# Kernel optimization log

Hardware: AMD Instinct MI355X
Metric: run time of the kernel (lower is better)

## Reference

```python
"""One inference step of a 1-layer hybrid streaming encoder (Griffin-style parallel branches).

Layer (per layer l < DEPTH):
  xn = RMSNorm(x)
  [x_rnn | x_pool | gate_logits] = xn @ w_in        (one combined input projection)
  branch A: causal depthwise conv (width 4) -> RG-LRU (block-diagonal gates, per-token scan)
  branch B: multi-scale causal trailing-mean pooling (windows 2,4,8,16 on 4 channel groups),
            minus the token, per-group linear map, per-channel scale
  merged = sigmoid(g_A) * (A @ w_br_lru) + sigmoid(g_B) * (B @ w_br_pool)
  x = x + merged @ w_out
  x = x + ConvFFN(RMSNorm(x))    (up-projection -> causal depthwise conv width 3 -> GeGLU -> down)
final RMSNorm.

Inputs:
  x_prompt (BATCH, SEQ, D_MODEL)           first SEQ frames of new streams (positions 0..SEQ-1)
  x_sample (DEC_BATCH, DEC_SEQ, D_MODEL)   next frames of running streams (positions PAST_LEN..)
  state_lru_h    (DEPTH, DEC_BATCH, D_RNN)                 RG-LRU hidden state
  state_lru_conv (DEPTH, DEC_BATCH, LRU_CONV-1, D_RNN)     last 3 RG-LRU conv input rows
  state_pool     (DEPTH, DEC_BATCH, POOL_HIST, D_POOL)     last 15 pooling input rows
  state_ffn_conv (DEPTH, DEC_BATCH, FFN_CONV-1, 2*D_FF)    last 2 up-projected FFN rows
  followed by the weights (leading DEPTH axis per layer, norm_final shared).
Output tuple:
  (y_prompt (BATCH, SEQ, D_MODEL), y_sample (DEC_BATCH, DEC_SEQ, D_MODEL),
   new_lru_h_prompt (DEPTH, BATCH, D_RNN), new_lru_conv_prompt (DEPTH, BATCH, 3, D_RNN),
   new_pool_prompt (DEPTH, BATCH, 15, D_POOL), new_ffn_conv_prompt (DEPTH, BATCH, 2, 2*D_FF),
   new_lru_h_sample (DEPTH, DEC_BATCH, D_RNN), new_lru_conv_sample (DEPTH, DEC_BATCH, 3, D_RNN),
   new_pool_sample (DEPTH, DEC_BATCH, 15, D_POOL), new_ffn_conv_sample (DEPTH, DEC_BATCH, 2, 2*D_FF))
"""
import jax, jax.numpy as jnp
from jax import lax

D_MODEL = 1024
BATCH = 8
SEQ = 4096
DEPTH = 1
DEC_BATCH = 16
DEC_SEQ = 16
PAST_LEN = 2048

D_RNN = D_MODEL
N_LRU_BLOCKS = 16
LRU_BLOCK = D_RNN // N_LRU_BLOCKS
LRU_CONV = 4
LRU_C = 8.0
D_POOL = D_MODEL
POOL_WINDOWS = (2, 4, 8, 16)
N_POOL_GROUPS = len(POOL_WINDOWS)
POOL_GROUP = D_POOL // N_POOL_GROUPS
POOL_HIST = max(POOL_WINDOWS) - 1
N_BRANCH = 2
D_IN = D_RNN + D_POOL + N_BRANCH * D_MODEL
D_FF = 3 * D_MODEL
FFN_CONV = 3
EPS = 1e-6


def rmsnorm(x, g):
    xf = x.astype(jnp.float32)
    y = xf * lax.rsqrt(jnp.mean(xf * xf, axis=-1, keepdims=True) + EPS)
    return (y * g.astype(jnp.float32)).astype(x.dtype)


def causal_dwconv(x, prev, w, b):
    width = w.shape[0]
    t_len = x.shape[1]
    buf = jnp.concatenate([prev.astype(x.dtype), x], axis=1)
    y = buf[:, 0:t_len] * w[0]
    for k in range(1, width):
        y = y + buf[:, k:k + t_len] * w[k]
    return y + b, buf[:, -(width - 1):]


def rg_lru(u, h0, w_a, b_a, w_x, b_x, lam):
    bsz, t_len, _ = u.shape
    ub = u.reshape(bsz, t_len, N_LRU_BLOCKS, LRU_BLOCK)
    r = jax.nn.sigmoid(jnp.einsum('btnc,ncd->btnd', ub, w_a).reshape(bsz, t_len, D_RNN) + b_a)
    i = jax.nn.sigmoid(jnp.einsum('btnc,ncd->btnd', ub, w_x).reshape(bsz, t_len, D_RNN) + b_x)
    log_a = (-LRU_C * r.astype(jnp.float32)) * jax.nn.softplus(-lam.astype(jnp.float32))
    a = jnp.exp(log_a)
    mult = jnp.sqrt(-jnp.expm1(2.0 * log_a))
    b = mult * (i * u).astype(jnp.float32)
    b = b.at[:, 0].add(a[:, 0] * h0.astype(jnp.float32))

    def combine(left, right):
        a1, b1 = left
        a2, b2 = right
        return a1 * a2, a2 * b1 + b2

    _, h = lax.associative_scan(combine, (a, b), axis=1)
    return h.astype(u.dtype), h[:, -1]


def multiscale_pool(p, prev, offset, w_pool, scale):
    bsz, t_len, _ = p.shape
    buf = jnp.concatenate([prev.astype(p.dtype), p], axis=1)
    buf_f = buf.astype(jnp.float32)
    cs = jnp.concatenate([jnp.zeros((bsz, 1, D_POOL), jnp.float32), jnp.cumsum(buf_f, axis=1)], axis=1)
    end = cs[:, POOL_HIST + 1:]
    pos = offset + jnp.arange(t_len)
    outs = []
    for g, w in enumerate(POOL_WINDOWS):
        sl = slice(g * POOL_GROUP, (g + 1) * POOL_GROUP)
        start = POOL_HIST + 1 - w
        s = end[..., sl] - cs[:, start:start + t_len, sl]
        cnt = jnp.minimum(pos + 1, w).astype(jnp.float32)[None, :, None]
        outs.append(s / cnt)
    pooled = (jnp.concatenate(outs, axis=-1) - p.astype(jnp.float32)).astype(p.dtype)
    pooled = pooled.reshape(bsz, t_len, N_POOL_GROUPS, POOL_GROUP)
    y = jnp.einsum('btgc,gcd->btgd', pooled, w_pool).reshape(bsz, t_len, D_POOL) * scale
    return y, buf[:, -POOL_HIST:]


def conv_ffn(xn, prev, w_up, w_conv, b_conv, w_down):
    h = xn @ w_up
    h, new_buf = causal_dwconv(h, prev, w_conv, b_conv)
    g, v = h[..., :D_FF], h[..., D_FF:]
    return (jax.nn.gelu(g) * v) @ w_down, new_buf


def trunk_layer(x, h0, lru_buf, pool_buf, ffn_buf, offset,
                norm_mix, w_in, conv_lru_w, conv_lru_b, w_ra, b_ra, w_ix, b_ix, lru_lambda,
                w_pool, pool_scale, w_br_lru, w_br_pool, w_out,
                norm_ffn, w_up, conv_ffn_w, conv_ffn_b, w_down):
    bsz, t_len, _ = x.shape
    xn = rmsnorm(x, norm_mix)
    z = xn @ w_in
    x_rnn = z[..., :D_RNN]
    x_pool = z[..., D_RNN:D_RNN + D_POOL]
    gate_logits = z[..., D_RNN + D_POOL:].reshape(bsz, t_len, N_BRANCH, D_MODEL)
    u, new_lru_buf = causal_dwconv(x_rnn, lru_buf, conv_lru_w, conv_lru_b)
    h, h_last = rg_lru(u, h0, w_ra, b_ra, w_ix, b_ix, lru_lambda)
    pp, new_pool_buf = multiscale_pool(x_pool, pool_buf, offset, w_pool, pool_scale)
    gates = jax.nn.sigmoid(gate_logits)
    merged = gates[:, :, 0] * (h @ w_br_lru) + gates[:, :, 1] * (pp @ w_br_pool)
    x = x + merged @ w_out
    f, new_ffn_buf = conv_ffn(rmsnorm(x, norm_ffn), ffn_buf, w_up, conv_ffn_w, conv_ffn_b, w_down)
    x = x + f
    return x, h_last, new_lru_buf, new_pool_buf, new_ffn_buf


def run_stack(x, st_h, st_lru, st_pool, st_ffn, offset, layer_w, norm_final):
    hs, lrus, pools, ffns = [], [], [], []
    for l in range(DEPTH):
        x, h_last, lb, pb, fb = trunk_layer(x, st_h[l], st_lru[l], st_pool[l], st_ffn[l], offset,
                                           *[w[l] for w in layer_w])
        hs.append(h_last)
        lrus.append(lb)
        pools.append(pb)
        ffns.append(fb)
    return (rmsnorm(x, norm_final), jnp.stack(hs), jnp.stack(lrus), jnp.stack(pools), jnp.stack(ffns))


def setup_inputs(seed: int = 0) -> dict:
    key = jax.random.key(seed)
    ks = jax.random.split(key, 32)

    def nrm(k, shape, scale):
        return jax.random.normal(k, shape, jnp.float32) * scale

    u_lam = jax.random.uniform(ks[12], (DEPTH, D_RNN), jnp.float32, 0.9, 0.999)
    return {
        'x_prompt': nrm(ks[0], (BATCH, SEQ, D_MODEL), 1.0),
        'x_sample': nrm(ks[1], (DEC_BATCH, DEC_SEQ, D_MODEL), 1.0),
        'state_lru_h': nrm(ks[2], (DEPTH, DEC_BATCH, D_RNN), 0.5),
        'state_lru_conv': nrm(ks[3], (DEPTH, DEC_BATCH, LRU_CONV - 1, D_RNN), 1.0),
        'state_pool': nrm(ks[4], (DEPTH, DEC_BATCH, POOL_HIST, D_POOL), 1.0),
        'state_ffn_conv': nrm(ks[5], (DEPTH, DEC_BATCH, FFN_CONV - 1, 2 * D_FF), 1.0),
        'norm_mix': 1.0 + nrm(ks[6], (DEPTH, D_MODEL), 0.02),
        'w_in': nrm(ks[7], (DEPTH, D_MODEL, D_IN), D_MODEL ** -0.5),
        'conv_lru_w': nrm(ks[8], (DEPTH, LRU_CONV, D_RNN), 0.5),
        'conv_lru_b': nrm(ks[9], (DEPTH, D_RNN), 0.02),
        'w_ra': nrm(ks[10], (DEPTH, N_LRU_BLOCKS, LRU_BLOCK, LRU_BLOCK), LRU_BLOCK ** -0.5),
        'b_ra': nrm(ks[11], (DEPTH, D_RNN), 0.02),
        'w_ix': nrm(ks[13], (DEPTH, N_LRU_BLOCKS, LRU_BLOCK, LRU_BLOCK), LRU_BLOCK ** -0.5),
        'b_ix': nrm(ks[14], (DEPTH, D_RNN), 0.02),
        'lru_lambda': jnp.log(u_lam) - jnp.log1p(-u_lam),
        'w_pool': nrm(ks[15], (DEPTH, N_POOL_GROUPS, POOL_GROUP, POOL_GROUP), POOL_GROUP ** -0.5),
        'pool_scale': 1.0 + nrm(ks[16], (DEPTH, D_POOL), 0.02),
        'w_br_lru': nrm(ks[17], (DEPTH, D_RNN, D_MODEL), D_RNN ** -0.5),
        'w_br_pool': nrm(ks[18], (DEPTH, D_POOL, D_MODEL), D_POOL ** -0.5),
        'w_out': nrm(ks[19], (DEPTH, D_MODEL, D_MODEL), D_MODEL ** -0.5),
        'norm_ffn': 1.0 + nrm(ks[20], (DEPTH, D_MODEL), 0.02),
        'w_up': nrm(ks[21], (DEPTH, D_MODEL, 2 * D_FF), D_MODEL ** -0.5),
        'conv_ffn_w': nrm(ks[22], (DEPTH, FFN_CONV, 2 * D_FF), 0.5),
        'conv_ffn_b': nrm(ks[23], (DEPTH, 2 * D_FF), 0.02),
        'w_down': nrm(ks[24], (DEPTH, D_FF, D_MODEL), D_FF ** -0.5),
        'norm_final': 1.0 + nrm(ks[25], (D_MODEL,), 0.02),
    }


def reference(x_prompt, x_sample, state_lru_h, state_lru_conv, state_pool, state_ffn_conv,
              norm_mix, w_in, conv_lru_w, conv_lru_b, w_ra, b_ra, w_ix, b_ix, lru_lambda,
              w_pool, pool_scale, w_br_lru, w_br_pool, w_out,
              norm_ffn, w_up, conv_ffn_w, conv_ffn_b, w_down, norm_final):
    layer_w = (norm_mix, w_in, conv_lru_w, conv_lru_b, w_ra, b_ra, w_ix, b_ix, lru_lambda,
               w_pool, pool_scale, w_br_lru, w_br_pool, w_out,
               norm_ffn, w_up, conv_ffn_w, conv_ffn_b, w_down)
    dt = x_prompt.dtype
    p_h0 = jnp.zeros((DEPTH, BATCH, D_RNN), jnp.float32)
    p_lru0 = jnp.zeros((DEPTH, BATCH, LRU_CONV - 1, D_RNN), dt)
    p_pool0 = jnp.zeros((DEPTH, BATCH, POOL_HIST, D_POOL), dt)
    p_ffn0 = jnp.zeros((DEPTH, BATCH, FFN_CONV - 1, 2 * D_FF), dt)
    y_prompt, p_h, p_lru, p_pool, p_ffn = run_stack(x_prompt, p_h0, p_lru0, p_pool0, p_ffn0, 0,
                                                    layer_w, norm_final)
    y_sample, s_h, s_lru, s_pool, s_ffn = run_stack(x_sample, state_lru_h, state_lru_conv, state_pool,
                                                    state_ffn_conv, PAST_LEN, layer_w, norm_final)
    return (y_prompt, y_sample, p_h, p_lru, p_pool, p_ffn, s_h, s_lru, s_pool, s_ffn)
```

## Files before the change

### kernel.hip

```cpp
#include <hip/hip_runtime.h>
#include <cstdio>
#include <cstdint>
#define MK_ONE_LAUNCH 1
namespace pg8 {
#define PG8_LAS __attribute__((address_space(3)))
typedef unsigned short bf16_t;
typedef short bf16x8 __attribute__((ext_vector_type(8)));
typedef float f32x4 __attribute__((ext_vector_type(4)));
typedef unsigned u32x4 __attribute__((ext_vector_type(4)));
typedef unsigned u32x2 __attribute__((ext_vector_type(2)));
constexpr int BM = 256, BK = 64, HALF = 128, HTB = HALF * BK * 2  , STAGE_BYTES = 8 * HTB, NXCD = 8, WGM = 8;

__host__ __device__ __forceinline__ int lds_byte(int r, int c) { const int st = (r >> 4) * 2 + (c >> 5), rr = r & 15, cc = c & 31, ob = rr * 64 + cc * 2; return st * 1024 + (ob ^ (((ob >> 9) & 1) << 5)); }
__host__ __device__ __forceinline__ void stage_rc(int b, int& R, int& C) { const int st = b / 1024, sb = b % 1024, swz = sb ^ (((sb >> 9) & 1) << 5); R = (st >> 1) * 16 + swz / 64; C = (st & 1) * 32 + (swz % 64) / 2; }
__host__ __device__ __forceinline__ int perm32(int rho) { const int n = rho >> 4, i = rho & 15; return 8 * (i >> 2) + 4 * n + (i & 3); }
__host__ __device__ __forceinline__ int amap_row(int R) { return 128 * (R >> 6) + 8 * (R & 15) + ((R >> 4) & 3); }

struct Unit { int pm, pn; };
struct Gemm { const bf16_t* A; const bf16_t* Bt; int K, lda, ldb; };

struct StaticOrder {
    int nM, nN, nwg, G, c;
    __host__ __device__ void init(int M, int N, int G_, int c_) { nM = M / BM; nN = N / BM; nwg = nM * nN; G = G_; c = c_; }
    __host__ __device__ bool next(int i, Unit& u) const {
        const long L = (long)i * G + c; if (L >= nwg) return false;
        int wgid = (int)L; { const int q = nwg / NXCD, r = nwg % NXCD, xcd = wgid % NXCD, off = wgid / NXCD; wgid = (xcd < r ? xcd * (q + 1) : r * (q + 1) + (xcd - r) * q) + off; }
        const int nig = WGM * nN, gid = wgid / nig, fm = gid * WGM, gsz = (nM - fm) < WGM ? (nM - fm) : WGM;
        u.pm = fm + ((wgid % nig) % gsz); u.pn = (wgid % nig) / gsz; return true;
    }
    __device__ __forceinline__ void a_ready(const Unit&) const {}
    __device__ __forceinline__ void done(const Unit&) const {}
};
struct StripOrder {
    int pm0, pn, cnt;
    __device__ __forceinline__ bool next(int i, Unit& u) const { if (i >= cnt) return false; u.pm = pm0 + i; u.pn = pn; return true; }
    __device__ __forceinline__ void a_ready(const Unit&) const {}
    __device__ __forceinline__ void done(const Unit&) const {}
};

__device__ __forceinline__ unsigned cvt_pk_bf16(float lo, float hi) { unsigned r; asm volatile("v_cvt_pk_bf16_f32 %0, %1, %2" : "=v"(r) : "v"(lo), "v"(hi)); return r; }

template <class Epi, class Sched, bool ALIGN_EPI = false, bool SP2 = false>
__device__ __forceinline__ void gemm_phase(PG8_LAS unsigned char* lds, const Gemm g, const Sched& S, const Epi& E) {
    const int tid = threadIdx.x, wid = __builtin_amdgcn_readfirstlane(tid >> 6), lane = tid & 63, wr = wid >> 2, wc = wid & 3, fr = lane & 15, fq = lane >> 4;
    const int K = g.K, nt = K / BK;
    unsigned voffA[2], voffB[2];
#pragma unroll
    for (int i = 0; i < 2; ++i) { int R, C; stage_rc(tid * 16 + i * 8192, R, C); const int Rb = Epi::PERM ? ((R & ~31) + perm32(R & 31)) : R; const int Ra = Epi::AMAP ? amap_row(R) : R;
        voffA[i] = (unsigned)(Ra * g.lda + C) * 2u; voffB[i] = (unsigned)(Rb * g.ldb + C) * 2u; }
    const size_t kstep = (size_t)(BK * 2);
    const size_t hstepA = Epi::AMAP ? (size_t)4 * g.lda * 2 : (size_t)HALF * g.lda * 2;
    const size_t hstepB = (size_t)HALF * g.ldb * 2;
    const size_t tstepA = (size_t)BM * g.lda * 2, tstepB = (size_t)BM * g.ldb * 2;
    const unsigned ldsw = (unsigned)wid * 1024u;
    const int aoff = lds_byte(wr * 64 + fr, fq * 8), boff = lds_byte(wc * 32 + fr, fq * 8);
#define PG8_SA(b, h) (((b) * 2 + (h)) * HTB)
#define PG8_SB(b, h) ((4 + (b) * 2 + (h)) * HTB)
#define PG8_STAGE(bufoff, gbase, voff) do { _Pragma("unroll") for (int _i = 0; _i < 2; ++_i) \
        __builtin_amdgcn_global_load_lds((const unsigned*)((const char*)(gbase) + (voff)[_i]), (PG8_LAS unsigned*)(lds + (bufoff) + ldsw + _i * 8192), 16, 0, 0); } while (0)
#define PG8_LDA(dst, b, h) do { _Pragma("unroll") for (int m = 0; m < 4; ++m) _Pragma("unroll") for (int k = 0; k < 2; ++k) dst[m][k] = *(const PG8_LAS bf16x8*)(lds + PG8_SA(b, h) + aoff + m * 2048 + k * 1024); } while (0)
#define PG8_LDB(dst, b, h) do { _Pragma("unroll") for (int n = 0; n < 2; ++n) _Pragma("unroll") for (int k = 0; k < 2; ++k) dst[n][k] = *(const PG8_LAS bf16x8*)(lds + PG8_SB(b, h) + boff + n * 2048 + k * 1024); } while (0)
#define PG8_MMA(ai, bj, At, Bt) do { __builtin_amdgcn_s_setprio(1); _Pragma("unroll") for (int m = 0; m < 4; ++m) _Pragma("unroll") for (int n = 0; n < 2; ++n) _Pragma("unroll") for (int k = 0; k < 2; ++k) \
        acc[ai][bj][m][n] = __builtin_amdgcn_mfma_f32_16x16x32_bf16(Bt[n][k], At[m][k], acc[ai][bj][m][n], 0, 0, 0); __builtin_amdgcn_s_setprio(0); } while (0)
#define PG8_WAIT_V(n) asm volatile("s_waitcnt vmcnt(" #n ")" ::: "memory")
#define PG8_WAIT_L(n) asm volatile("s_waitcnt lgkmcnt(" #n ")" ::: "memory")
#define PG8_BAR __builtin_amdgcn_s_barrier()
#define PG8_SCHED __builtin_amdgcn_sched_barrier(0)
    Unit cur, nxt; int ui = 0;
    if (!S.next(0, cur)) return;
    f32x4 acc[2][2][4][2];
#pragma unroll
    for (int a = 0; a < 2; ++a)
#pragma unroll
        for (int b = 0; b < 2; ++b)
#pragma unroll
            for (int m = 0; m < 4; ++m)
#pragma unroll
                for (int n = 0; n < 2; ++n) acc[a][b][m][n] = (f32x4){0.f, 0.f, 0.f, 0.f};
    bf16x8 At[4][2], B0[2][2], B1[2][2];
    const char* cA = (const char*)g.A + (size_t)cur.pm * tstepA; const char* cB = (const char*)g.Bt + (size_t)cur.pn * tstepB;
    S.a_ready(cur);
    if constexpr (SP2) {
        PG8_STAGE(PG8_SB(0, 0), cB, voffB); PG8_STAGE(PG8_SB(0, 1), cB + hstepB, voffB); PG8_STAGE(PG8_SA(0, 0), cA, voffA); PG8_STAGE(PG8_SA(0, 1), cA + hstepA, voffA);
        if (wr == 1) PG8_BAR;
        PG8_WAIT_V(2); PG8_BAR;
        PG8_STAGE(PG8_SB(1, 0), cB + kstep, voffB); PG8_STAGE(PG8_SA(1, 0), cA + kstep, voffA); PG8_STAGE(PG8_SB(1, 1), cB + hstepB + kstep, voffB);
        PG8_WAIT_V(6); PG8_BAR;
    } else {
        PG8_STAGE(PG8_SB(0, 0), cB, voffB); PG8_STAGE(PG8_SA(0, 0), cA, voffA); PG8_STAGE(PG8_SB(0, 1), cB + hstepB, voffB); PG8_STAGE(PG8_SA(0, 1), cA + hstepA, voffA);
        if (wr == 1) PG8_BAR;
        PG8_WAIT_V(4); PG8_BAR;
        PG8_STAGE(PG8_SB(1, 0), cB + kstep, voffB); PG8_STAGE(PG8_SA(1, 0), cA + kstep, voffA); PG8_STAGE(PG8_SB(1, 1), cB + hstepB + kstep, voffB);
        PG8_WAIT_V(6); PG8_BAR;
    }
    for (;;) {
        const bool has_next = S.next(ui + 1, nxt);
        const char* nA = has_next ? (const char*)g.A + (size_t)nxt.pm * tstepA : cA; const char* nB = has_next ? (const char*)g.Bt + (size_t)nxt.pn * tstepB : cB;
        for (int t = 0; t < nt; t += 2) {
            const bool last = (t == nt - 2);
            const char* a1 = cA + (size_t)(t + 1) * kstep;
            const char* a2 = last ? nA : cA + (size_t)(t + 2) * kstep; const char* b2 = last ? nB : cB + (size_t)(t + 2) * kstep;
            const char* a3 = a2 + kstep; const char* b3 = b2 + kstep;
            if (last && has_next) S.a_ready(nxt);
            if constexpr (Epi::MID) { if (t == (nt >> 1)) {
                if (wr == 0) PG8_BAR; E.template mid<2, 2>(acc, cur, 0, 0, wr, wc, fr, fq); if (wr == 1) PG8_BAR; } }
            if constexpr (SP2) {
            PG8_LDB(B0, 0, 0); PG8_LDB(B1, 0, 1); PG8_SCHED; PG8_LDA(At, 0, 0); PG8_STAGE(PG8_SA(1, 1), a1 + hstepA, voffA);
            PG8_WAIT_V(8); PG8_WAIT_L(0); PG8_BAR; PG8_MMA(0, 0, At, B0); PG8_MMA(0, 1, At, B1); PG8_BAR; PG8_SCHED;
            PG8_LDA(At, 0, 1); PG8_STAGE(PG8_SB(0, 0), b2, voffB); PG8_STAGE(PG8_SB(0, 1), b2 + hstepB, voffB); PG8_STAGE(PG8_SA(0, 0), a2, voffA);
            PG8_WAIT_V(8); PG8_WAIT_L(0); PG8_BAR; PG8_MMA(1, 0, At, B0); PG8_MMA(1, 1, At, B1); PG8_BAR; PG8_SCHED;
            PG8_LDB(B0, 1, 0); PG8_LDB(B1, 1, 1); PG8_SCHED; PG8_LDA(At, 1, 0); PG8_STAGE(PG8_SA(0, 1), a2 + hstepA, voffA);
            PG8_WAIT_V(8); PG8_WAIT_L(0); PG8_BAR; PG8_MMA(0, 0, At, B0); PG8_MMA(0, 1, At, B1); PG8_BAR; PG8_SCHED;
            PG8_LDA(At, 1, 1); PG8_STAGE(PG8_SB(1, 0), b3, voffB); PG8_STAGE(PG8_SB(1, 1), b3 + hstepB, voffB); PG8_STAGE(PG8_SA(1, 0), a3, voffA);
            PG8_WAIT_V(8); PG8_WAIT_L(0); PG8_BAR; PG8_MMA(1, 0, At, B0); PG8_MMA(1, 1, At, B1); PG8_BAR; PG8_SCHED;
            } else {
            PG8_LDB(B0, 0, 0); PG8_SCHED; PG8_LDA(At, 0, 0); PG8_STAGE(PG8_SA(1, 1), a1 + hstepA, voffA);
            PG8_WAIT_L(8); PG8_BAR; PG8_WAIT_L(0); PG8_MMA(0, 0, At, B0); PG8_BAR; PG8_SCHED;
            PG8_LDB(B1, 0, 1); PG8_STAGE(PG8_SB(0, 0), b2, voffB);
            PG8_BAR; PG8_WAIT_L(0); PG8_MMA(0, 1, At, B1); PG8_BAR;
            PG8_LDA(At, 0, 1); PG8_STAGE(PG8_SA(0, 0), a2, voffA);
            PG8_BAR; PG8_WAIT_L(0); PG8_MMA(1, 0, At, B0); PG8_BAR; PG8_SCHED;
            PG8_STAGE(PG8_SB(0, 1), b2 + hstepB, voffB);
            PG8_WAIT_V(6); PG8_BAR; PG8_MMA(1, 1, At, B1); PG8_BAR;
            PG8_LDB(B0, 1, 0); PG8_SCHED; PG8_LDA(At, 1, 0); PG8_STAGE(PG8_SA(0, 1), a2 + hstepA, voffA);
            PG8_WAIT_L(8); PG8_BAR; PG8_WAIT_L(0); PG8_MMA(0, 0, At, B0); PG8_BAR; PG8_SCHED;
            PG8_LDB(B1, 1, 1); PG8_STAGE(PG8_SB(1, 0), b3, voffB);
            PG8_BAR; PG8_WAIT_L(0); PG8_MMA(0, 1, At, B1); PG8_BAR;
            PG8_LDA(At, 1, 1); PG8_STAGE(PG8_SA(1, 0), a3, voffA);
            PG8_BAR; PG8_WAIT_L(0); PG8_MMA(1, 0, At, B0); PG8_BAR; PG8_SCHED;
            PG8_STAGE(PG8_SB(1, 1), b3 + hstepB, voffB);
            PG8_WAIT_V(6); PG8_BAR; PG8_MMA(1, 1, At, B1); PG8_BAR;
            }
        }
        if constexpr (ALIGN_EPI) { if (wr == 0) PG8_BAR; }
        E.template run<2, 2>(acc, cur, 0, 0, wr, wc, fr, fq); S.done(cur);
        if (!has_next) break;
#pragma unroll
        for (int a = 0; a < 2; ++a)
#pragma unroll
            for (int b = 0; b < 2; ++b)
#pragma unroll
                for (int m = 0; m < 4; ++m)
#pragma unroll
                    for (int n = 0; n < 2; ++n) acc[a][b][m][n] = (f32x4){0.f, 0.f, 0.f, 0.f};
        cur = nxt; cA = nA; cB = nB; ++ui;
        if constexpr (ALIGN_EPI) { if (wr == 1) PG8_BAR; }
    }
    PG8_WAIT_V(0);
    if constexpr (!ALIGN_EPI) { if (wr == 0) PG8_BAR; }
    PG8_BAR;
#undef PG8_SA
#undef PG8_SB
#undef PG8_STAGE
#undef PG8_LDA
#undef PG8_LDB
#undef PG8_MMA
#undef PG8_WAIT_V
#undef PG8_WAIT_L
#undef PG8_BAR
#undef PG8_SCHED
}

template <int NB, class Epi>
__device__ __forceinline__ void sub_gemm(PG8_LAS unsigned char* lds, const Gemm g, int pm, int pn, int ai0, int bj0, const Epi& E) {
    int tid_ = threadIdx.x; asm volatile("" : "+v"(tid_));
    const int tid = tid_, wid = __builtin_amdgcn_readfirstlane(tid >> 6), lane = tid & 63, wr = wid >> 2, wc = wid & 3, fr = lane & 15, fq = lane >> 4;
    const int nt = g.K / BK;
    unsigned voffA[2], voffB[2];
#pragma unroll
    for (int i = 0; i < 2; ++i) { int R, C; stage_rc(tid * 16 + i * 8192, R, C); const int Rb = Epi::PERM ? ((R & ~31) + perm32(R & 31)) : R;
        voffA[i] = (unsigned)(R * g.lda + C) * 2u; voffB[i] = (unsigned)(Rb * g.ldb + C) * 2u; }
    const size_t kstep = (size_t)(BK * 2), hstepB = (size_t)HALF * g.ldb * 2;
    const unsigned ldsw = (unsigned)wid * 1024u;
    const int aoff = lds_byte(wr * 64 + fr, fq * 8), boff = lds_byte(wc * 32 + fr, fq * 8);
    const char* cA = (const char*)g.A + ((size_t)pm * BM + (size_t)ai0 * HALF) * g.lda * 2; const char* cB = (const char*)g.Bt + ((size_t)pn * BM + (size_t)bj0 * HALF) * g.ldb * 2;
    constexpr int NBUF = (NB == 1) ? 4 : 2, LPT = 2 * (1 + NB);
#define SG_BUF(b, j) ((b) * (1 + NB) * HTB + (j) * HTB)
#define SG_STAGE(bufoff, gbase, voff) do { _Pragma("unroll") for (int _i = 0; _i < 2; ++_i) \
        __builtin_amdgcn_global_load_lds((const unsigned*)((const char*)(gbase) + (voff)[_i]), (PG8_LAS unsigned*)(lds + (bufoff) + ldsw + _i * 8192), 16, 0, 0); } while (0)
#define SG_STAGE_TILE(t_) do { const int b_ = (t_) % NBUF; SG_STAGE(SG_BUF(b_, 0), cA + (size_t)(t_) * kstep, voffA); \
        _Pragma("unroll") for (int j = 0; j < NB; ++j) SG_STAGE(SG_BUF(b_, 1 + j), cB + j * hstepB + (size_t)(t_) * kstep, voffB); } while (0)
    f32x4 acc[1][NB][4][2];
#pragma unroll
    for (int b = 0; b < NB; ++b)
#pragma unroll
        for (int m = 0; m < 4; ++m)
#pragma unroll
            for (int n = 0; n < 2; ++n) acc[0][b][m][n] = (f32x4){0.f, 0.f, 0.f, 0.f};
#pragma unroll
    for (int t = 0; t < NBUF - 1; ++t) SG_STAGE_TILE(t);
#pragma unroll 1
    for (int t = 0; t < nt; ++t) {
        const int cur = t % NBUF;
        if constexpr (Epi::MID) { if (t == (nt >> 1)) E.template mid<1, NB>(acc, Unit{pm, pn}, ai0 * HALF, bj0 * HALF, wr, wc, fr, fq); }
        if (t + NBUF - 1 < nt) { SG_STAGE_TILE(t + NBUF - 1); asm volatile("s_waitcnt vmcnt(%0)" :: "n"((NBUF - 1) * LPT) : "memory"); }
        else if (NBUF >= 3 && t + 2 < nt) asm volatile("s_waitcnt vmcnt(%0)" :: "n"(NBUF >= 3 ? 2 * LPT : 0) : "memory");
        else if (NBUF >= 2 && t + 1 < nt) asm volatile("s_waitcnt vmcnt(%0)" :: "n"(LPT) : "memory");
        else asm volatile("s_waitcnt vmcnt(0)" ::: "memory");
        __builtin_amdgcn_s_barrier();
        bf16x8 At[4][2], Bf[NB][2][2];
#pragma unroll
        for (int m = 0; m < 4; ++m)
#pragma unroll
            for (int k = 0; k < 2; ++k) At[m][k] = *(const PG8_LAS bf16x8*)(lds + SG_BUF(cur, 0) + aoff + m * 2048 + k * 1024);
#pragma unroll
        for (int j = 0; j < NB; ++j)
#pragma unroll
            for (int n = 0; n < 2; ++n)
#pragma unroll
                for (int k = 0; k < 2; ++k) Bf[j][n][k] = *(const PG8_LAS bf16x8*)(lds + SG_BUF(cur, 1 + j) + boff + n * 2048 + k * 1024);
        asm volatile("s_waitcnt lgkmcnt(0)" ::: "memory"); __builtin_amdgcn_sched_barrier(0);
#pragma unroll
        for (int j = 0; j < NB; ++j)
#pragma unroll
            for (int m = 0; m < 4; ++m)
#pragma unroll
                for (int n = 0; n < 2; ++n)
#pragma unroll
                    for (int k = 0; k < 2; ++k) acc[0][j][m][n] = __builtin_amdgcn_mfma_f32_16x16x32_bf16(Bf[j][n][k], At[m][k], acc[0][j][m][n], 0, 0, 0);
        __builtin_amdgcn_s_barrier();
    }
    E.template run<1, NB>(acc, Unit{pm, pn}, ai0 * HALF, bj0 * HALF, wr, wc, fr, fq);
#undef SG_BUF
#undef SG_STAGE
#undef SG_STAGE_TILE
}
}
constexpr int NWAVES = 8;
constexpr int DM = 1024, NBATCH = 8, SEQ = 4096, SBATCH = 16, SSEQ = 16, PAST = 2048;
constexpr int MP = NBATCH * SEQ, MS = SBATCH * SSEQ, M = MP + MS, NTILE = M / 256, STILE = MP / 256;
constexpr int DIN = 4096, DFF = 3072, DUP = 6144;
constexpr float EPS = 1e-6f;
constexpr size_t OFF_Y = 0, OFF_HP = (size_t)M * DM, OFF_LCP = OFF_HP + NBATCH * DM, OFF_PLP = OFF_LCP + NBATCH * 3 * DM, OFF_FCP = OFF_PLP + NBATCH * 15 * DM,
                 OFF_HS = OFF_FCP + NBATCH * 2 * DUP, OFF_LCS = OFF_HS + SBATCH * DM, OFF_PLS = OFF_LCS + SBATCH * 3 * DM, OFF_FCS = OFF_PLS + SBATCH * 15 * DM,
                 OUT_TOTAL = OFF_FCS + SBATCH * 2 * DUP;
constexpr size_t MiB = 1u << 20;
constexpr size_t WS_CTL = 0, CTL_ZERO_BYTES = 64 * 1024;
constexpr size_t WS_WIN = 1 * MiB, WS_WCAT = 9 * MiB, WS_WOUT = 13 * MiB, WS_WUP = 15 * MiB, WS_WDN = 27 * MiB, WS_WG = 33 * MiB;
constexpr size_t WS_SSQ = 33 * MiB + 512 * 1024, WS_SSQ2 = 37 * MiB + 768 * 1024, WS_SUMM = WS_SSQ;
static_assert(WS_SSQ + (size_t)M * 128 <= WS_SSQ2 && WS_SSQ2 + (size_t)M * 128 <= 42 * MiB, "ssq map");
constexpr size_t WS_R0 = 42 * MiB, WS_R1 = 107 * MiB, WS_R2 = 236 * MiB, WS_R3 = 365 * MiB, WS_WBP = 494 * MiB, WS_WPOOL = 496 * MiB, WS_HA = 497 * MiB, WS_HB = 499 * MiB, WS_END = 501 * MiB;
static_assert((size_t)M * DM * 2 <= WS_R1 - WS_R0 && (size_t)M * 2048 * 2 <= WS_R2 - WS_R1 && (size_t)M * 2048 * 2 <= WS_R3 - WS_R2 && (size_t)M * 2048 * 2 <= WS_END - WS_R3 && (size_t)M * DFF * 2 <= WS_END - WS_R2, "ws map");
constexpr int CW_BAR = 1024, CW_PANEL = 8192;
constexpr int RING_BYTES = 131072;
constexpr int MISC_OFF = RING_BYTES, RS_OFF = RING_BYTES + 512, EDGE_START_OFF = RS_OFF + 4096, EDGE_MID_OFF = EDGE_START_OFF + 2048, EDGE_PREV_OFF = EDGE_MID_OFF + 2048;
constexpr int CWL_OFF = EDGE_PREV_OFF + 4096;
constexpr int LDS_BYTES = 155648;
static_assert(CWL_OFF + 4096 <= LDS_BYTES, "LDS map");

#define GAS __attribute__((address_space(1)))
#define LAS __attribute__((address_space(3)))
typedef unsigned short bf16;
typedef unsigned v4u __attribute__((ext_vector_type(4)));
typedef unsigned v2u __attribute__((ext_vector_type(2)));
typedef float f32x4 __attribute__((ext_vector_type(4)));
typedef short bf16x8 __attribute__((ext_vector_type(8)));
#define LDS_WAIT() asm volatile("s_waitcnt lgkmcnt(0)" ::: "memory")
#define VM_WAIT() asm volatile("s_waitcnt vmcnt(0)" ::: "memory")
__device__ __forceinline__ unsigned f2bf(float f) { unsigned u = __builtin_bit_cast(unsigned, f); return (u + 0x7fffu + ((u >> 16) & 1u)) >> 16; }
__device__ __forceinline__ unsigned pk2(float lo, float hi) { return f2bf(lo) | (f2bf(hi) << 16); }
__device__ __forceinline__ float bflo(unsigned w) { return __builtin_bit_cast(float, w << 16); }
__device__ __forceinline__ float bfhi(unsigned w) { return __builtin_bit_cast(float, w & 0xffff0000u); }
__device__ __forceinline__ float sigmoidf_fast(float x) { return __builtin_amdgcn_rcpf(1.0f + __builtin_amdgcn_exp2f(-1.4426950408889634f * x)); }
__device__ __forceinline__ float gelu_tanh(float g) { const float z = g * (1.0f + 0.044715f * g * g); return g * __builtin_amdgcn_rcpf(1.0f + __builtin_amdgcn_exp2f(-2.302208198f * z)); }
__device__ __forceinline__ float dpp_shr1(float v) { return __builtin_bit_cast(float, __builtin_amdgcn_update_dpp(__builtin_bit_cast(int, v), __builtin_bit_cast(int, v), 0x111  , 0xf, 0xf, false)); }
__device__ __forceinline__ float wave_sum(float v) {
#pragma unroll
    for (int o = 1; o < 64; o <<= 1) v += __shfl_xor(v, o);
    return v;
}

#define XB_TMO      128
#define XB_XCNT(j)  (256  + 64 * (j))
#define XB_XSUB(j)  (1280 + 64 * (j))
#define XB_XGEN(j)  (2304 + 64 * (j))
#define XB_TOP      3328
#define XB_TOPGEN   3392
#define XCD_BAR_WORDS 3456
#define XB_SPIN_CAP (1u << 20)
static_assert((CW_BAR + XCD_BAR_WORDS) <= CW_PANEL && (CW_PANEL + 32 * 132) * 4 <= (int)CTL_ZERO_BYTES, "control words inside the memset region");
__device__ __forceinline__ unsigned xb_ld(unsigned* p)              { return __hip_atomic_load(p, __ATOMIC_RELAXED, __HIP_MEMORY_SCOPE_AGENT); }
__device__ __forceinline__ unsigned xb_add(unsigned* p, unsigned v) { return __hip_atomic_fetch_add(p, v, __ATOMIC_RELAXED, __HIP_MEMORY_SCOPE_AGENT); }
__device__ __forceinline__ unsigned xb_xcc_id() { return (unsigned)__builtin_amdgcn_s_getreg((3 << 11) | 20) & 0xFu; }
#define XB_SPIN(cond, bar) do { unsigned _sp = 0; while (cond) { __builtin_amdgcn_s_sleep(1); \
    if ((++_sp & 255u) == 0u) { if (xb_ld(&(bar)[XB_TMO])) break; if (_sp > XB_SPIN_CAP) { atomicAdd(&(bar)[XB_TMO], 1u); break; } } } } while (0)
struct XcdBarrier { unsigned* bar; unsigned x; volatile LAS unsigned* st; };
__device__ __forceinline__ XcdBarrier xcd_barrier_post(unsigned* bar, volatile LAS unsigned* st) {
    XcdBarrier b; b.bar = bar; b.x = xb_xcc_id(); b.st = st;
    if (threadIdx.x == 0) (void)xb_add(&bar[XB_XCNT(b.x)], 1u);
    return b;
}
__device__ __forceinline__ void xcd_barrier_complete(unsigned* bar, unsigned x, unsigned& nloc, unsigned& nx) {
    const unsigned G = gridDim.x * gridDim.y * gridDim.z;
    unsigned sum, cnt, mine, sp = 0u;
    for (;;) {
        sum = 0u; cnt = 0u; mine = 0u;
#pragma unroll
        for (unsigned j = 0; j < 16; ++j) { const unsigned c = xb_ld(&bar[XB_XCNT(j)]); sum += c; cnt += (c > 0u) ? 1u : 0u; mine = (j == x) ? c : mine; }
        if (sum == G) break;
        __builtin_amdgcn_s_sleep(1);
        if ((++sp & 255u) == 0u) { if (xb_ld(&bar[XB_TMO])) break; if (sp > XB_SPIN_CAP) { atomicAdd(&bar[XB_TMO], 1u); break; } }
    }
    nloc = mine > 0u ? mine : 1u; nx = cnt > 0u ? cnt : 1u;
}
__device__ __forceinline__ void xcd_barrier(const XcdBarrier& b) {
    asm volatile("s_waitcnt vmcnt(0)" ::: "memory");
    __syncthreads();
    if (threadIdx.x == 0) {
        unsigned* bar = b.bar;
        __builtin_amdgcn_s_waitcnt(0);
        unsigned nloc = b.st[0], nx = b.st[1];
        if (nloc == 0u) { xcd_barrier_complete(bar, b.x, nloc, nx); b.st[0] = nloc; b.st[1] = nx; }
        const unsigned old = xb_add(&bar[XB_XSUB(b.x)], 1u);
        const unsigned gen = old / nloc;
        if (old + 1u == (gen + 1u) * nloc) {
            __builtin_amdgcn_fence(__ATOMIC_RELEASE, "agent");
            asm volatile("s_waitcnt vmcnt(0)" ::: "memory");
            const unsigned og = xb_add(&bar[XB_TOP], 1u);
            const unsigned tg = og / nx;
            if (og + 1u == (tg + 1u) * nx) xb_add(&bar[XB_TOPGEN], 1u);
            else XB_SPIN(xb_ld(&bar[XB_TOPGEN]) == tg, bar);
            __builtin_amdgcn_fence(__ATOMIC_ACQUIRE, "agent");
            xb_add(&bar[XB_XGEN(b.x)], 1u);
            asm volatile("s_waitcnt vmcnt(0)" ::: "memory");
        } else {
            XB_SPIN(xb_ld(&bar[XB_XGEN(b.x)]) == gen, bar);
            __builtin_amdgcn_fence(__ATOMIC_ACQUIRE, "agent");
            asm volatile("s_waitcnt vmcnt(0)" ::: "memory");
        }
    }
    __syncthreads();
}

struct KP {
    const float* in[26];
    float* out; unsigned char* ws;
    int ph_lo, ph_hi;
};
enum { I_XP = 0, I_XS, I_STH, I_STLC, I_STPOOL, I_STFFN, I_NMIX, I_WIN, I_CLW, I_CLB, I_WRA, I_BRA, I_WIX, I_BIX, I_LAM, I_WPOOL, I_PSCALE, I_WBRL, I_WBRP, I_WOUT, I_NFFN, I_WUP, I_CFW, I_CFB, I_WDN, I_NFIN };

using pg8::Unit;
struct EpiZ {
    static constexpr bool PERM = true, AMAP = false, MID = false;
    bf16* ZR; bf16* G;
    template <int NA, int NB> __device__ __forceinline__ void run(f32x4 (&acc)[NA][NB][4][2], const Unit& u, int rowoff, int coloff, int wr, int wc, int fr, int fq) const {
        const int row0 = u.pm * 256 + rowoff + wr * 64 + fr;
        if (u.pn < 8) {
            const int col0 = u.pn * 256 + coloff + wc * 32 + 8 * fq;
#pragma unroll
            for (int ai = 0; ai < NA; ++ai)
#pragma unroll
                for (int m = 0; m < 4; ++m) { bf16* rowp = ZR + (size_t)(row0 + ai * 128 + m * 16) * 2048 + col0;
#pragma unroll
                    for (int bj = 0; bj < NB; ++bj) { const f32x4 v0 = acc[ai][bj][m][0], v1 = acc[ai][bj][m][1];
                        v4u w; w.x = pg8::cvt_pk_bf16(v0[0], v0[1]); w.y = pg8::cvt_pk_bf16(v0[2], v0[3]); w.z = pg8::cvt_pk_bf16(v1[0], v1[1]); w.w = pg8::cvt_pk_bf16(v1[2], v1[3]);
                        *(v4u*)(rowp + bj * 128) = w; } }
        } else if constexpr (NB == 2) {
            const int col0 = (u.pn - 8) * 128 + wc * 32 + 8 * fq;
#pragma unroll
            for (int ai = 0; ai < NA; ++ai)
#pragma unroll
                for (int m = 0; m < 4; ++m) { bf16* rowp = G + (size_t)(row0 + ai * 128 + m * 16) * 2048 + col0; f32x4 r[2], b[2];
#pragma unroll
                    for (int n = 0; n < 2; ++n)
#pragma unroll
                        for (int e = 0; e < 4; ++e) { const float ea = __builtin_amdgcn_exp2f(-1.4426950408889634f * acc[ai][0][m][n][e]), eb = __builtin_amdgcn_exp2f(-1.4426950408889634f * acc[ai][1][m][n][e]);
                            b[n][e] = __builtin_amdgcn_rcpf(1.0f + eb); r[n][e] = fminf((1.0f + eb) * __builtin_amdgcn_rcpf(1.0f + ea), 3.0e38f); }
                    v4u w; w.x = pg8::cvt_pk_bf16(r[0][0], r[0][1]); w.y = pg8::cvt_pk_bf16(r[0][2], r[0][3]); w.z = pg8::cvt_pk_bf16(r[1][0], r[1][1]); w.w = pg8::cvt_pk_bf16(r[1][2], r[1][3]);
                    *(v4u*)rowp = w;
                    w.x = pg8::cvt_pk_bf16(b[0][0], b[0][1]); w.y = pg8::cvt_pk_bf16(b[0][2], b[0][3]); w.z = pg8::cvt_pk_bf16(b[1][0], b[1][1]); w.w = pg8::cvt_pk_bf16(b[1][2], b[1][3]);
                    *(v4u*)(rowp + 1024) = w; }
        }
    }
};
struct EpiBr {
    static constexpr bool PERM = true, AMAP = false, MID = true;
    const bf16* G; bf16* MG;
    template <int NA, int NB> __device__ __forceinline__ void mid(f32x4 (&acc)[NA][NB][4][2], const Unit& u, int rowoff, int coloff, int wr, int wc, int fr, int fq) const {
        int pm_ = u.pm, pn_ = u.pn; asm volatile("" : "+s"(pm_), "+s"(pn_));
        const int row0 = pm_ * 256 + rowoff + wr * 64 + fr, col0 = pn_ * 256 + coloff + wc * 32 + 8 * fq;
#pragma unroll
        for (int ai = 0; ai < NA; ++ai)
#pragma unroll
            for (int m = 0; m < 4; ++m) { const size_t row = (size_t)(row0 + ai * 128 + m * 16);
#pragma unroll
                for (int bj = 0; bj < NB; ++bj) { const int col = col0 + bj * 128;
                    const v4u ga = *(const v4u*)(G + row * 2048 + col);
                    acc[ai][bj][m][0] *= (f32x4){bflo(ga.x), bfhi(ga.x), bflo(ga.y), bfhi(ga.y)}; acc[ai][bj][m][1] *= (f32x4){bflo(ga.z), bfhi(ga.z), bflo(ga.w), bfhi(ga.w)}; } }
    }
    template <int NA, int NB> __device__ __forceinline__ void run(f32x4 (&acc)[NA][NB][4][2], const Unit& u, int rowoff, int coloff, int wr, int wc, int fr, int fq) const {
        const int row0 = u.pm * 256 + rowoff + wr * 64 + fr, col0 = u.pn * 256 + coloff + wc * 32 + 8 * fq;
#pragma unroll
        for (int ai = 0; ai < NA; ++ai)
#pragma unroll
            for (int m = 0; m < 4; ++m) { const size_t row = (size_t)(row0 + ai * 128 + m * 16);
#pragma unroll
                for (int bj = 0; bj < NB; ++bj) { const int col = col0 + bj * 128;
                    const v4u gw = *(const v4u*)(G + row * 2048 + 1024 + col);
                    const f32x4 g0 = {bflo(gw.x), bfhi(gw.x), bflo(gw.y), bfhi(gw.y)}, g1 = {bflo(gw.z), bfhi(gw.z), bflo(gw.w), bfhi(gw.w)};
                    const f32x4 v0 = acc[ai][bj][m][0] * g0, v1 = acc[ai][bj][m][1] * g1;
                    v4u w; w.x = pg8::cvt_pk_bf16(v0[0], v0[1]); w.y = pg8::cvt_pk_bf16(v0[2], v0[3]); w.z = pg8::cvt_pk_bf16(v1[0], v1[1]); w.w = pg8::cvt_pk_bf16(v1[2], v1[3]);
                    *(v4u*)(MG + row * 1024 + col) = w; } }
    }
};
template <bool DOWN> struct EpiRes {
    static constexpr bool PERM = true, AMAP = false, MID = false;
    const float* xp; const float* xs; float* Y; bf16* X1B; float* SSQ; LAS unsigned char* lx;
    template <int NA, int NB> __device__ __forceinline__ void run(f32x4 (&acc)[NA][NB][4][2], const Unit& u, int rowoff, int coloff, int wr, int wc, int fr, int fq) const {
        int pm_ = u.pm, pn_ = u.pn, fr_ = fr, fq_ = fq, wr_ = wr, wc_ = wc, tid = threadIdx.x;
        asm volatile("" : "+s"(pm_), "+s"(pn_), "+v"(fr_), "+v"(fq_), "+s"(wr_), "+s"(wc_), "+v"(tid));
        LAS float* P = (LAS float*)(lx + RS_OFF);
        const int lrow0 = rowoff + wr_ * 64 + fr_, col0 = pn_ * 256 + coloff + wc_ * 32 + 8 * fq_, bj0 = coloff >> 7;
        const float* xb = (pm_ < STILE ? xp : xs - (size_t)MP * DM);
#pragma unroll
        for (int ai = 0; ai < NA; ++ai)
#pragma unroll
            for (int m = 0; m < 4; ++m) { const int lrow = lrow0 + ai * 128 + m * 16; const size_t row = (size_t)pm_ * 256 + lrow;
#pragma unroll
                for (int bj = 0; bj < NB; ++bj) { const size_t off = row * 1024 + col0 + bj * 128; f32x4 v0, v1;
                    if (!DOWN) { v0 = acc[ai][bj][m][0] + *(const f32x4*)(xb + off); v1 = acc[ai][bj][m][1] + *(const f32x4*)(xb + off + 4); }
                    else { const v4u w = *(const v4u*)(X1B + off); v0 = acc[ai][bj][m][0] + (f32x4){bflo(w.x), bfhi(w.x), bflo(w.y), bfhi(w.y)}; v1 = acc[ai][bj][m][1] + (f32x4){bflo(w.z), bfhi(w.z), bflo(w.w), bfhi(w.w)}; }
                    float s = (v0[0] * v0[0] + v0[1] * v0[1]) + (v0[2] * v0[2] + v0[3] * v0[3]) + (v1[0] * v1[0] + v1[1] * v1[1]) + (v1[2] * v1[2] + v1[3] * v1[3]);
                    if (!DOWN) { v4u w; w.x = pg8::cvt_pk_bf16(v0[0], v0[1]); w.y = pg8::cvt_pk_bf16(v0[2], v0[3]); w.z = pg8::cvt_pk_bf16(v1[0], v1[1]); w.w = pg8::cvt_pk_bf16(v1[2], v1[3]);
                        *(v4u*)(X1B + off) = w; }
                    else { *(f32x4*)(Y + off) = v0; *(f32x4*)(Y + off + 4) = v1; }
                    s += __shfl_xor(s, 16); s += __shfl_xor(s, 32);
                    if (fq_ == 0) P[lrow * 8 + (bj0 + bj) * 4 + wc_] = s; } }
        asm volatile("s_waitcnt lgkmcnt(0)" ::: "memory"); __builtin_amdgcn_s_barrier(); asm volatile("" ::: "memory");
        if (tid < NA * 128) { const int lrow = rowoff + tid; const LAS f32x4* pp = (const LAS f32x4*)(P + lrow * 8); float* d = SSQ + ((size_t)pm_ * 256 + lrow) * 8 + pn_ * 2;
            if (NA == 2) { const f32x4 a = pp[0], b = pp[1]; d[0] = (a[0] + a[1]) + (a[2] + a[3]); d[1] = (b[0] + b[1]) + (b[2] + b[3]); }
            else { const f32x4 a = pp[bj0]; d[bj0] = (a[0] + a[1]) + (a[2] + a[3]); } }
    }
};
__device__ __forceinline__ float row_rs(const float* SSQ, size_t row) {
    const f32x4* q = (const f32x4*)(SSQ + row * 8); const f32x4 a = q[0], b = q[1];
    return 1.0f / sqrtf((((a[0] + a[1]) + (a[2] + a[3])) + ((b[0] + b[1]) + (b[2] + b[3]))) * (1.f / DM) + EPS);
}
struct EpiFinal {
    static constexpr bool PERM = true, AMAP = false, MID = false;
    float* Y; const bf16* X1B; const float* gf; float* XS; unsigned* cnt; unsigned* tmo; LAS unsigned char* lx;
    template <int NA, int NB> __device__ __forceinline__ void run(f32x4 (&acc)[NA][NB][4][2], const Unit& u, int rowoff, int coloff, int wr, int wc, int fr, int fq) const {
        LAS float* P = (LAS float*)(lx + RS_OFF); LAS float* S = P + 2048;
        int tid = threadIdx.x, pm_ = u.pm, pn_ = u.pn, fr_ = fr, fq_ = fq, wr_ = wr, wc_ = wc;
        asm volatile("" : "+v"(tid), "+s"(pm_), "+s"(pn_), "+v"(fr_), "+v"(fq_), "+s"(wr_), "+s"(wc_));
        const int wid = tid >> 6, lane = tid & 63;
        const int lrow0 = rowoff + wr_ * 64 + fr_, col0 = pn_ * 256 + coloff + wc_ * 32 + 8 * fq_, bj0 = coloff >> 7;
#pragma unroll
        for (int ai = 0; ai < NA; ++ai)
#pragma unroll
            for (int m = 0; m < 4; ++m) { const int lrow = lrow0 + ai * 128 + m * 16; const size_t row = (size_t)pm_ * 256 + lrow;
#pragma unroll
                for (int bj = 0; bj < NB; ++bj) { const size_t off = row * 1024 + col0 + bj * 128;
                    { const v4u w = *(const v4u*)(X1B + off); acc[ai][bj][m][0] += (f32x4){bflo(w.x), bfhi(w.x), bflo(w.y), bfhi(w.y)}; acc[ai][bj][m][1] += (f32x4){bflo(w.z), bfhi(w.z), bflo(w.w), bfhi(w.w)}; }
                    const f32x4 v0 = acc[ai][bj][m][0], v1 = acc[ai][bj][m][1];
                    float s = (v0[0] * v0[0] + v0[1] * v0[1]) + (v0[2] * v0[2] + v0[3] * v0[3]) + (v1[0] * v1[0] + v1[1] * v1[1]) + (v1[2] * v1[2] + v1[3] * v1[3]);
                    s += __shfl_xor(s, 16); s += __shfl_xor(s, 32);
                    if (fq_ == 0) P[lrow * 8 + (bj0 + bj) * 4 + wc_] = s; } }
        asm volatile("s_waitcnt lgkmcnt(0)" ::: "memory"); __builtin_amdgcn_s_barrier(); asm volatile("" ::: "memory");
        constexpr int RPW = (NA == 2) ? 32 : 16;
        const int nslot = (NA == 2) ? 4 : 8, slot = (NA == 2) ? pn_ : 2 * pn_ + bj0;
        const int prow = rowoff + wid * RPW + (lane & (RPW - 1));
        float* xs = XS + (size_t)pm_ * 2048;
        if (lane < RPW) { const LAS float* pp = P + prow * 8 + (NA == 2 ? 0 : bj0 * 4); float t = (pp[0] + pp[1]) + (pp[2] + pp[3]); if (NA == 2) t += (pp[4] + pp[5]) + (pp[6] + pp[7]);
            __hip_atomic_store(xs + slot * 256 + prow, t, __ATOMIC_RELAXED, __HIP_MEMORY_SCOPE_AGENT); }
        asm volatile("s_waitcnt vmcnt(0)" ::: "memory");
        unsigned* c = cnt + 32 * ((NA == 2) ? pm_ : (STILE + (rowoff >> 7)));
        if (lane == 0) __hip_atomic_fetch_add(c, 1u, __ATOMIC_RELAXED, __HIP_MEMORY_SCOPE_AGENT);
        if (wid == 0) { const unsigned want = 8u * (unsigned)nslot; unsigned sp = 0;
            while ((unsigned)__builtin_amdgcn_readfirstlane(__hip_atomic_load(c, __ATOMIC_RELAXED, __HIP_MEMORY_SCOPE_AGENT)) < want) {
                __builtin_amdgcn_s_sleep(1);
                if ((++sp & 255u) == 0u) { if (__builtin_amdgcn_readfirstlane(__hip_atomic_load(tmo, __ATOMIC_RELAXED, __HIP_MEMORY_SCOPE_AGENT)) != 0u) break; if (sp > (1u << 20)) { if (lane == 0) atomicAdd(tmo, 1u); break; } } } }
        asm volatile("s_waitcnt vmcnt(0) lgkmcnt(0)" ::: "memory"); __builtin_amdgcn_s_barrier(); asm volatile("" ::: "memory");
        if (lane < RPW) { float t = 0.f;
#pragma unroll
            for (int k = 0; k < 8; ++k) if (k < nslot) t += __hip_atomic_load(xs + k * 256 + prow, __ATOMIC_RELAXED, __HIP_MEMORY_SCOPE_AGENT);
            S[prow] = 1.0f / sqrtf(t * (1.f / DM) + EPS); }
        asm volatile("s_waitcnt lgkmcnt(0)" ::: "memory"); __builtin_amdgcn_s_barrier(); asm volatile("" ::: "memory");
        f32x4 gg[NB][2];
#pragma unroll
        for (int bj = 0; bj < NB; ++bj) { gg[bj][0] = *(const f32x4*)(gf + col0 + bj * 128); gg[bj][1] = *(const f32x4*)(gf + col0 + bj * 128 + 4); }
#pragma unroll
        for (int ai = 0; ai < NA; ++ai)
#pragma unroll
            for (int m = 0; m < 4; ++m) { const int lrow = lrow0 + ai * 128 + m * 16; const size_t row = (size_t)pm_ * 256 + lrow; const float rs = S[lrow];
#pragma unroll
                for (int bj = 0; bj < NB; ++bj) { const size_t off = row * 1024 + col0 + bj * 128;
                    *(f32x4*)(Y + off) = acc[ai][bj][m][0] * rs * gg[bj][0]; *(f32x4*)(Y + off + 4) = acc[ai][bj][m][1] * rs * gg[bj][1]; } }
    }
};
struct EpiW {
    static constexpr bool PERM = true, AMAP = false, MID = false;
    bf16* O;
    template <int NA, int NB> __device__ __forceinline__ void run(f32x4 (&acc)[NA][NB][4][2], const Unit& u, int rowoff, int coloff, int wr, int wc, int fr, int fq) const {
        const int row0 = u.pm * 256 + rowoff + wr * 64 + fr, col0 = u.pn * 256 + coloff + wc * 32 + 8 * fq;
#pragma unroll
        for (int ai = 0; ai < NA; ++ai)
#pragma unroll
            for (int m = 0; m < 4; ++m)
#pragma unroll
                for (int bj = 0; bj < NB; ++bj) { const f32x4 v0 = acc[ai][bj][m][0], v1 = acc[ai][bj][m][1];
                    v4u w; w.x = pg8::cvt_pk_bf16(v0[0], v0[1]); w.y = pg8::cvt_pk_bf16(v0[2], v0[3]); w.z = pg8::cvt_pk_bf16(v1[0], v1[1]); w.w = pg8::cvt_pk_bf16(v1[2], v1[3]);
                    *(v4u*)(O + (size_t)(row0 + ai * 128 + m * 16) * 2048 + col0 + bj * 128) = w; }
    }
};
template <bool AM> struct EpiNull {
    static constexpr bool PERM = true, AMAP = AM, MID = false;
    template <int NA, int NB> __device__ __forceinline__ void run(f32x4 (&acc)[NA][NB][4][2], const Unit&, int, int, int, int, int, int) const {
#pragma unroll
        for (int ai = 0; ai < NA; ++ai)
#pragma unroll
            for (int bj = 0; bj < NB; ++bj)
#pragma unroll
                for (int m = 0; m < 4; ++m) { asm volatile("" :: "v"(acc[ai][bj][m][0]), "v"(acc[ai][bj][m][1])); }
    }
};
struct EpiZScratch {
    static constexpr bool PERM = true, AMAP = false, MID = false;
    bf16* scr;
    template <int NA, int NB> __device__ __forceinline__ void run(f32x4 (&acc)[NA][NB][4][2], const Unit& u, int rowoff, int coloff, int wr, int wc, int fr, int fq) const {
        const int row0 = wr * 64 + fr, col0 = wc * 32 + 8 * fq;
#pragma unroll
        for (int ai = 0; ai < NA; ++ai)
#pragma unroll
            for (int m = 0; m < 4; ++m) { bf16* rowp = scr + (size_t)(row0 + ai * 128 + m * 16) * 256 + col0;
#pragma unroll
                for (int bj = 0; bj < NB; ++bj) { f32x4 v0 = acc[ai][bj][m][0], v1 = acc[ai][bj][m][1];
                    v4u w; w.x = pg8::cvt_pk_bf16(v0[0], v0[1]); w.y = pg8::cvt_pk_bf16(v0[2], v0[3]); w.z = pg8::cvt_pk_bf16(v1[0], v1[1]); w.w = pg8::cvt_pk_bf16(v1[2], v1[3]);
                    *(v4u*)(rowp + bj * 128) = w; } }
    }
};
struct EpiUpS {
    static constexpr bool PERM = true, AMAP = false, MID = false;
    bf16* ACT; const float* cw; const float* cb; const float* stf; float* ofs; const float* SSQ;
    template <int NA, int NB> __device__ __forceinline__ void run(f32x4 (&acc)[NA][NB][4][2], const Unit& u, int rowoff, int coloff, int wr, int wc, int fr, int fq) const {
        static_assert(NA == 1 && NB == 2, "sample FFN epilogue works on half sub-units");
        int pn_ = u.pn, ro_ = rowoff, fr_ = fr, fq_ = fq, wr_ = wr, wc_ = wc; asm volatile("" : "+s"(pn_), "+s"(ro_), "+v"(fr_), "+v"(fq_), "+s"(wr_), "+s"(wc_));
        const int cbase = 32 * wc_ + 8 * fq_, gcol = 128 * pn_ + cbase;
#pragma unroll
        for (int m = 0; m < 4; ++m) {
            asm volatile("" ::: "memory");
            const int lrow = ro_ + wr_ * 64 + m * 16 + fr_, seq = lrow >> 4; const size_t row = (size_t)MP + lrow;
            const float rs = row_rs(SSQ, row);
            unsigned pk[4];
#pragma unroll
            for (int n = 0; n < 2; ++n) { f32x4 gc;
#pragma unroll
                for (int bj = 0; bj < 2; ++bj) { const int oc = bj * DFF + gcol + 4 * n;
                    const f32x4 w0 = *(const f32x4*)(cw + oc), w1 = *(const f32x4*)(cw + DUP + oc), w2 = *(const f32x4*)(cw + 2 * DUP + oc), bb = *(const f32x4*)(cb + oc);
                    const f32x4 h = acc[0][bj][m][n] * rs; f32x4 hm1, hm2;
#pragma unroll
                    for (int e = 0; e < 4; ++e) { hm1[e] = __shfl_up(h[e], 1, 16); hm2[e] = __shfl_up(h[e], 2, 16); }
                    if (fr_ < 2) { const f32x4 s1 = *(const f32x4*)(stf + (size_t)(seq * 2 + 1) * DUP + oc); if (fr_ == 0) { hm1 = s1; hm2 = *(const f32x4*)(stf + (size_t)(seq * 2 + 0) * DUP + oc); } else hm2 = s1; }
                    if (fr_ >= 14) *(f32x4*)(ofs + (size_t)(seq * 2 + (fr_ - 14)) * DUP + oc) = h;
                    const f32x4 c = bb + w0 * hm2 + w1 * hm1 + w2 * h;
                    if (bj == 0) gc = c;
                    else { f32x4 a;
#pragma unroll
                        for (int e = 0; e < 4; ++e) a[e] = gelu_tanh(gc[e]) * c[e];
                        pk[2 * n] = pg8::cvt_pk_bf16(a[0], a[1]); pk[2 * n + 1] = pg8::cvt_pk_bf16(a[2], a[3]); } } }
            v4u w; w.x = pk[0]; w.y = pk[1]; w.z = pk[2]; w.w = pk[3];
            *(v4u*)(ACT + row * DFF + gcol) = w;
        }
    }
};
struct EpiUp {
    static constexpr bool PERM = true, AMAP = true, MID = false;
    bf16* ACT; const float* cw; const float* cb; const float* stf; float* ofp; float* ofs; LAS unsigned char* lx; int pm0; bf16* scr; float* HA; float* HB;
    template <int NA, int NB> __device__ __forceinline__ void run(f32x4 (&acc)[NA][NB][4][2], const Unit& u, int, int, int wr, int wc, int fr, int fq) const {
        int pm_ = u.pm, pn_ = u.pn, fr_ = fr, fq_ = fq; asm volatile("" : "+s"(pm_), "+s"(pn_), "+v"(fr_), "+v"(fq_));
        const bool samp = (pm_ == STILE); const int j = pm_ - pm0;
        const LAS float* RS = (const LAS float*)(lx + RS_OFF) + j * 256 + 128 * wr + 8 * fr_;
        const f32x4 rsa = *(const LAS f32x4*)RS, rsb = *(const LAS f32x4*)(RS + 4);
        const float rs[8] = {rsa[0], rsa[1], rsa[2], rsa[3], rsb[0], rsb[1], rsb[2], rsb[3]};
        const int cbase = 32 * wc + 8 * fq_, gcol = 128 * pn_ + cbase;
        const LAS float* Ein = (const LAS float*)(lx + (wr == 0 ? (j == 0 ? EDGE_START_OFF : EDGE_PREV_OFF + 2048 * (j & 1)) : EDGE_MID_OFF));
        LAS float* Eout = (LAS float*)(lx + (wr == 0 ? EDGE_MID_OFF : EDGE_PREV_OFF + 2048 * ((j + 1) & 1)));
        const int seq = samp ? (8 * wr + (fr_ >> 1)) : (pm_ >> 4);
        const bool lastp = (!samp) && !scr && ((pm_ & 15) == 15) && wr == 1 && fr_ == 15;
        if (!samp && fr_ == 15) {
#pragma unroll
            for (int n = 0; n < 2; ++n)
#pragma unroll
                for (int bj = 0; bj < 2; ++bj) { const int cc = bj * 128 + cbase + 4 * n;
                    *(LAS f32x4*)(Eout + cc) = acc[1][bj][2][n] * rs[6]; *(LAS f32x4*)(Eout + 256 + cc) = acc[1][bj][3][n] * rs[7]; } }
        asm volatile("s_waitcnt lgkmcnt(0)" ::: "memory"); __builtin_amdgcn_s_barrier(); asm volatile("" ::: "memory");
        const size_t astr = scr ? 128 : DFF;
        bf16* ap = scr ? scr + (size_t)(128 * wr + 8 * fr_) * 128 + cbase : ACT + (size_t)(pm_ * 256 + 128 * wr + 8 * fr_) * DFF + gcol;
#pragma unroll
        for (int n = 0; n < 2; ++n) {
            f32x4 gc[8];
#pragma unroll
            for (int bj = 0; bj < 2; ++bj) {
                const int cc = bj * 128 + cbase + 4 * n, oc = bj * DFF + gcol + 4 * n;
                const LAS float* cwl = (const LAS float*)(lx + CWL_OFF) + cc;
                const f32x4 w0 = *(const LAS f32x4*)cwl, w1 = *(const LAS f32x4*)(cwl + 256), w2 = *(const LAS f32x4*)(cwl + 512), bb = *(const LAS f32x4*)(cwl + 768);
                const f32x4 h6 = acc[1][bj][2][n] * rs[6], h7 = acc[1][bj][3][n] * rs[7];
                f32x4 hm1, hm2;
#pragma unroll
                for (int e = 0; e < 4; ++e) { hm1[e] = dpp_shr1(h7[e]); hm2[e] = dpp_shr1(h6[e]); }
                if (!samp) {
                    if (fr_ == 0) { hm2 = *(const LAS f32x4*)(Ein + cc); hm1 = *(const LAS f32x4*)(Ein + 256 + cc); }
                    if (lastp) { *(f32x4*)(ofp + (size_t)(seq * 2 + 0) * DUP + oc) = h6; *(f32x4*)(ofp + (size_t)(seq * 2 + 1) * DUP + oc) = h7; }
                    if (j == 3 && wr == 1 && fr_ == 15 && !scr) { float* ha = HA + ((size_t)((pm0 >> 2) + 1) * 24 + pn_) * 512 + cc; *(f32x4*)ha = h6; *(f32x4*)(ha + 256) = h7; }
                    if (j == 0 && wr == 0 && fr_ == 0 && !scr) { float* hb = HB + ((size_t)(pm0 >> 2) * 24 + pn_) * 512 + cc; *(f32x4*)hb = acc[0][bj][0][n] * rs[0]; *(f32x4*)(hb + 256) = acc[0][bj][1][n] * rs[1]; }
                } else {
                    if (!(fr_ & 1)) { hm2 = *(const f32x4*)(stf + (size_t)(seq * 2 + 0) * DUP + oc); hm1 = *(const f32x4*)(stf + (size_t)(seq * 2 + 1) * DUP + oc); }
                    else { *(f32x4*)(ofs + (size_t)(seq * 2 + 0) * DUP + oc) = h6; *(f32x4*)(ofs + (size_t)(seq * 2 + 1) * DUP + oc) = h7; }
                }
                f32x4 p2 = hm2, p1 = hm1;
#pragma unroll
                for (int q = 0; q < 8; ++q) {
                    const f32x4 hq = (q == 6) ? h6 : (q == 7) ? h7 : acc[q >> 2][bj][q & 3][n] * rs[q];
                    const f32x4 c = bb + w0 * p2 + w1 * p1 + w2 * hq;
                    p2 = p1; p1 = hq;
                    if (bj == 0) gc[q] = c;
                    else { f32x4 a;
#pragma unroll
                        for (int e = 0; e < 4; ++e) a[e] = gelu_tanh(gc[q][e]) * c[e];
                        v2u w; w.x = pg8::cvt_pk_bf16(a[0], a[1]); w.y = pg8::cvt_pk_bf16(a[2], a[3]);
                        *(v2u*)(ap + (size_t)q * astr + 4 * n) = w; }
                }
            }
        }
        LDS_WAIT();
    }
};
template <class RowMap>
__device__ __forceinline__ void p0_transpose_item(const float* W, int ldw, int k0, int n0, bf16* WT, size_t ldt, int kcol0, RowMap drow, const float* kscale, LAS float* scr, int lane) {
    float tv[32];
#pragma unroll
    for (int i = 0; i < 32; ++i) { const int kk = 2 * i + (lane >> 5); tv[i] = W[(size_t)(k0 + kk) * ldw + n0 + (lane & 31)]; }
    if (kscale) {
#pragma unroll
        for (int i = 0; i < 32; ++i) tv[i] *= kscale[k0 + 2 * i + (lane >> 5)]; }
#pragma unroll
    for (int i = 0; i < 32; ++i) scr[(2 * i + (lane >> 5)) * 33 + (lane & 31)] = tv[i];
    LDS_WAIT(); asm volatile("" ::: "memory");
    const int c = lane & 7;
#pragma unroll
    for (int j = 0; j < 4; ++j) { const int n = (lane >> 3) + 8 * j; const LAS float* s = scr + (8 * c) * 33 + n;
        v4u o; o.x = pk2(s[0 * 33], s[1 * 33]); o.y = pk2(s[2 * 33], s[3 * 33]); o.z = pk2(s[4 * 33], s[5 * 33]); o.w = pk2(s[6 * 33], s[7 * 33]);
        *(v4u*)(WT + (size_t)drow(n0 + n) * ldt + kcol0 + k0 + 8 * c) = o; }
    LDS_WAIT(); asm volatile("" ::: "memory");
}
struct RowId { __device__ __forceinline__ int operator()(int n) const { return n; } };
struct RowGate { __device__ __forceinline__ int operator()(int n) const { if (n < 2048) return n; const int c = n - 2048, br = c >> 10, cc = c & 1023; return 2048 + (cc >> 7) * 256 + br * 128 + (cc & 127); } };
struct RowUp { __device__ __forceinline__ int operator()(int n) const { const int half = n >= DFF ? 1 : 0, c = n - half * DFF; return (c >> 7) * 256 + half * 128 + (c & 127); } };

__device__ __forceinline__ void p0_prologue(const KP& p, LAS unsigned char* lds, int vcu, int G, int wave, int lane) {
    LAS float* scr = (LAS float*)(lds + wave * 16384);
    const int gw = vcu * NWAVES + wave, NGW = G * NWAVES;
    unsigned char* ws = p.ws;
    bf16* Win_t = (bf16*)(ws + WS_WIN); bf16* Wg_t = (bf16*)(ws + WS_WG); bf16* Wbp_t = (bf16*)(ws + WS_WBP); bf16* Wpool_b = (bf16*)(ws + WS_WPOOL);
    constexpr int I_IN = (DM / 64) * (DIN / 32), I_SQ = (DM / 64) * (DM / 32), I_G = 32 * 2, I_PC = 4 * 256 * 256 / 512;
    constexpr int NITEMS = I_IN + I_SQ + I_G + I_PC;
    for (int it = gw; it < NITEMS; it += NGW) {
        int r = it;
        if (r < I_IN) { const int nblk = DIN / 32; p0_transpose_item(p.in[I_WIN], DIN, 64 * (r / nblk), 32 * (r % nblk), Win_t, DM, 0, RowGate(), nullptr, scr, lane); continue; } r -= I_IN;
        if (r < I_SQ) { const int nblk = DM / 32; p0_transpose_item(p.in[I_WBRP], DM, 64 * (r / nblk), 32 * (r % nblk), Wbp_t, DM, 0, RowId(), p.in[I_PSCALE], scr, lane); continue; } r -= I_SQ;
        if (r < I_G) { const int mat = r >> 1, nb = r & 1; const float* W = (mat < 16 ? p.in[I_WRA] : p.in[I_WIX]) + (size_t)(mat & 15) * 4096;
          p0_transpose_item(W, 64, 0, 32 * nb, Wg_t + (size_t)mat * 4096, 64, 0, RowId(), nullptr, scr, lane); continue; } r -= I_G;
        { const float* s = p.in[I_WPOOL] + (size_t)r * 512 + lane * 8; const f32x4 a = *(const f32x4*)s, b = *(const f32x4*)(s + 4);
          v4u o; o.x = pk2(a[0], a[1]); o.y = pk2(a[2], a[3]); o.z = pk2(b[0], b[1]); o.w = pk2(b[2], b[3]); *(v4u*)(Wpool_b + (size_t)r * 512 + lane * 8) = o; }
    }
    {
        bf16* XN = (bf16*)(ws + WS_R0); const float* g1 = p.in[I_NMIX];
        f32x4 gv[4];
#pragma unroll
        for (int j = 0; j < 4; ++j) gv[j] = *((const f32x4*)g1 + lane + 64 * j);
        for (int m0 = gw; m0 < M; m0 += 4 * NGW) {
            f32x4 v[4][4]; float s[4];
#pragma unroll
            for (int r = 0; r < 4; ++r) { const int m = m0 + r * NGW; s[r] = 0.f;
                if (m < M) { const float* xrow = m < MP ? p.in[I_XP] + (size_t)m * DM : p.in[I_XS] + (size_t)(m - MP) * DM; const f32x4* xr = (const f32x4*)xrow + lane;
#pragma unroll
                    for (int j = 0; j < 4; ++j) v[r][j] = xr[64 * j]; } }
#pragma unroll
            for (int r = 0; r < 4; ++r) { const int m = m0 + r * NGW;
                if (m < M) {
#pragma unroll
                    for (int j = 0; j < 4; ++j) s[r] += (v[r][j][0] * v[r][j][0] + v[r][j][1] * v[r][j][1]) + (v[r][j][2] * v[r][j][2] + v[r][j][3] * v[r][j][3]);
                    const float rstd = 1.0f / sqrtf(wave_sum(s[r]) * (1.f / DM) + EPS);
                    v2u* o8 = (v2u*)(XN + (size_t)m * DM) + lane;
#pragma unroll
                    for (int j = 0; j < 4; ++j) { const f32x4 y = v[r][j] * rstd * gv[j]; v2u o; o.x = pk2(y[0], y[1]); o.y = pk2(y[2], y[3]); o8[64 * j] = o; } } }
        }
    }
}
__device__ __forceinline__ void p1_weights(const KP& p, LAS unsigned char* lds, int gw, int NGW, int wave, int lane) {
    LAS float* scr = (LAS float*)(lds + wave * 16384);
    unsigned char* ws = p.ws;
    bf16* Wcat_t = (bf16*)(ws + WS_WCAT); bf16* Wout_t = (bf16*)(ws + WS_WOUT); bf16* Wup_t = (bf16*)(ws + WS_WUP); bf16* Wdn_t = (bf16*)(ws + WS_WDN);
    constexpr int I_UP = (DM / 64) * (DUP / 32), I_SQ = (DM / 64) * (DM / 32), I_DN = (DFF / 64) * (DM / 32);
    for (int it = gw; it < I_UP + 2 * I_SQ + I_DN; it += NGW) {
        int r = it;
        if (r < I_SQ) { const int nblk = DM / 32; p0_transpose_item(p.in[I_WBRL], DM, 64 * (r / nblk), 32 * (r % nblk), Wcat_t, 2048, 0, RowId(), nullptr, scr, lane); continue; } r -= I_SQ;
        if (r < I_SQ) { const int nblk = DM / 32; p0_transpose_item(p.in[I_WOUT], DM, 64 * (r / nblk), 32 * (r % nblk), Wout_t, DM, 0, RowId(), nullptr, scr, lane); continue; } r -= I_SQ;
        if (r < I_UP) { const int nblk = DUP / 32; p0_transpose_item(p.in[I_WUP], DUP, 64 * (r / nblk), 32 * (r % nblk), Wup_t, DM, 0, RowUp(), p.in[I_NFFN]  , scr, lane); continue; } r -= I_UP;
        { const int nblk = DM / 32; p0_transpose_item(p.in[I_WDN], DM, 64 * (r / nblk), 32 * (r % nblk), Wdn_t, DFF, 0, RowId(), nullptr, scr, lane); }
    }
}

constexpr int XR_OFF = 0, XR_BYTES = 16 * 19 * 128, SEG_OFF = 40960, CIN_OFF = 45056;
template <bool FINAL>
__device__ __forceinline__ void lru_unit(const KP& p, LAS unsigned char* lds, int pm, int n, int tid, int lane, int wave) {
    constexpr bool samp = true;
    const bf16* ZR = (const bf16*)(p.ws + WS_R1); const bf16* Wg_t = (const bf16*)(p.ws + WS_WG);
    typedef float f32x2v __attribute__((ext_vector_type(2)));
    f32x2v* SUMM = (f32x2v*)(p.ws + WS_SUMM);
    bf16* HP = (bf16*)(p.ws + WS_R3);
    LAS unsigned char* XR = lds + XR_OFF; LAS f32x2v* SEG = (LAS f32x2v*)(lds + SEG_OFF); LAS float* CIN = (LAS float*)(lds + CIN_OFF);
    const int t0 = samp ? 0 : 256 * (pm & 15);
    __syncthreads();
    for (int idx = tid; idx < 304 * 8; idx += NWAVES * 64) {
        const int row = idx >> 3, ck = idx & 7, g = row / 19, k = row - g * 19, tt = 16 * g + k - 3;
        v4u v = {0u, 0u, 0u, 0u};
        if (!samp) { if (t0 + tt >= 0) v = *(const v4u*)(ZR + (size_t)(pm * 256 + tt) * 2048 + n * 64 + ck * 8); }
        else if (k < 3) { const float* s = p.in[I_STLC] + (size_t)(g * 3 + k) * DM + n * 64 + ck * 8; const f32x4 a = *(const f32x4*)s, b = *(const f32x4*)(s + 4);
            v.x = pk2(a[0], a[1]); v.y = pk2(a[2], a[3]); v.z = pk2(b[0], b[1]); v.w = pk2(b[2], b[3]); }
        else v = *(const v4u*)(ZR + (size_t)(MP + 16 * g + k - 3) * 2048 + n * 64 + ck * 8);
        *(LAS v4u*)(XR + row * 128 + ck * 16) = v;
    }
    if (FINAL && !samp && tid < 64) {
        const int npre = pm & 15; f32x2v sv[15];
#pragma unroll
        for (int k = 0; k < 15; ++k) sv[k] = (k < npre) ? SUMM[(size_t)(pm - npre + k) * DM + n * 64 + tid] : (f32x2v){1.f, 0.f};
        float c = 0.f;
#pragma unroll
        for (int k = 0; k < 15; ++k) c = sv[k].y + sv[k].x * c;
        CIN[tid] = c;
    }
    __syncthreads();
    const int i16 = lane & 15, fq = lane >> 4;
    const float* cwl = p.in[I_CLW]; const float* cbl = p.in[I_CLB];
    bf16x8 fa[2][2];
#pragma unroll
    for (int ks = 0; ks < 2; ++ks) {
        const int ch0 = 32 * ks + 8 * fq; f32x4 w[4][2], bb[2];
#pragma unroll
        for (int tp = 0; tp < 4; ++tp) { w[tp][0] = *(const f32x4*)(cwl + tp * DM + n * 64 + ch0); w[tp][1] = *(const f32x4*)(cwl + tp * DM + n * 64 + ch0 + 4); }
        bb[0] = *(const f32x4*)(cbl + n * 64 + ch0); bb[1] = *(const f32x4*)(cbl + n * 64 + ch0 + 4);
#pragma unroll
        for (int m = 0; m < 2; ++m) {
            const int tau = 8 * (i16 >> 2) + 4 * m + (i16 & 3), T = 32 * wave + tau, rb = (T >> 4) * 19 + (T & 15);
            f32x4 u0 = bb[0], u1 = bb[1];
#pragma unroll
            for (int tp = 0; tp < 4; ++tp) { const v4u x = *(const LAS v4u*)(XR + (rb + tp) * 128 + ch0 * 2);
                u0 += w[tp][0] * (f32x4){bflo(x.x), bfhi(x.x), bflo(x.y), bfhi(x.y)}; u1 += w[tp][1] * (f32x4){bflo(x.z), bfhi(x.z), bflo(x.w), bfhi(x.w)}; }
            v4u f; f.x = pk2(u0[0], u0[1]); f.y = pk2(u0[2], u0[3]); f.z = pk2(u1[0], u1[1]); f.w = pk2(u1[2], u1[3]);
            fa[m][ks] = __builtin_bit_cast(bf16x8, f);
        }
    }
    float hloc[4][8], pc[4][8], P8[4], H8[4];
    const int T0 = 32 * wave + 8 * fq, rb0 = (T0 >> 4) * 19 + (T0 & 15);
#pragma unroll
    for (int nb = 0; nb < 4; ++nb) {
        const int ch = 16 * nb + i16, gch = n * 64 + ch;
        f32x4 aR[2] = {{0.f, 0.f, 0.f, 0.f}, {0.f, 0.f, 0.f, 0.f}}, aI[2] = {{0.f, 0.f, 0.f, 0.f}, {0.f, 0.f, 0.f, 0.f}};
#pragma unroll
        for (int ks = 0; ks < 2; ++ks) {
            const bf16x8 bR = *(const bf16x8*)(Wg_t + (size_t)(n * 64 + ch) * 64 + 8 * fq + 32 * ks);
            const bf16x8 bI = *(const bf16x8*)(Wg_t + (size_t)((16 + n) * 64 + ch) * 64 + 8 * fq + 32 * ks);
#pragma unroll
            for (int m = 0; m < 2; ++m) { aR[m] = __builtin_amdgcn_mfma_f32_16x16x32_bf16(fa[m][ks], bR, aR[m], 0, 0, 0); aI[m] = __builtin_amdgcn_mfma_f32_16x16x32_bf16(fa[m][ks], bI, aI[m], 0, 0, 0); }
        }
        float x[11];
#pragma unroll
        for (int r = 0; r < 11; ++r) x[r] = __builtin_bit_cast(float, (unsigned)(*(const LAS unsigned short*)(XR + (rb0 + r) * 128 + ch * 2)) << 16);
        const float c0 = cwl[gch], c1 = cwl[DM + gch], c2 = cwl[2 * DM + gch], c3 = cwl[3 * DM + gch], cbv = cbl[gch];
        const float bra = p.in[I_BRA][gch], bix = p.in[I_BIX][gch], lam = p.in[I_LAM][gch];
        const float zz = -lam, sp = fmaxf(zz, 0.f) + log1pf(expf(-fabsf(zz))), c8 = -8.0f * sp;
        float hl = 0.f, P = 1.f;
#pragma unroll
        for (int q = 0; q < 8; ++q) {
            const float u = cbv + c0 * x[q] + c1 * x[q + 1] + c2 * x[q + 2] + c3 * x[q + 3];
            const float r = sigmoidf_fast(aR[q >> 2][q & 3] + bra), ig = sigmoidf_fast(aI[q >> 2][q & 3] + bix);
            const float la = r * c8, a = __builtin_amdgcn_exp2f(la * 1.4426950408889634f);
            const float x2 = 2.0f * la, em_small = -x2 * (1.0f + x2 * (0.5f + x2 * (0.16666667f + x2 * 0.041666668f))), em = (x2 > -0.05f) ? em_small : (1.0f - a * a);
            const float b = sqrtf(em) * ig * u;
            hl = a * hl + b; P = P * a;
            hloc[nb][q] = hl; pc[nb][q] = P;
        }
        P8[nb] = P; H8[nb] = hl;
    }
    float Pf[4][4], Hf[4][4];
#pragma unroll
    for (int nb = 0; nb < 4; ++nb)
#pragma unroll
        for (int f = 0; f < 4; ++f) { Pf[nb][f] = __shfl(P8[nb], i16 + 16 * f); Hf[nb][f] = __shfl(H8[nb], i16 + 16 * f); }
    if (!samp) {
        if (fq == 0) {
#pragma unroll
            for (int nb = 0; nb < 4; ++nb) { float hw = 0.f, pw = 1.f;
#pragma unroll
                for (int f = 0; f < 4; ++f) { hw = Hf[nb][f] + Pf[nb][f] * hw; pw *= Pf[nb][f]; }
                SEG[wave * 64 + 16 * nb + i16] = (f32x2v){pw, hw}; }
        }
        __syncthreads();
        if (!FINAL) {
            if (tid < 64) { float hu = 0.f, pu = 1.f;
#pragma unroll
                for (int w = 0; w < 8; ++w) { const f32x2v s = SEG[w * 64 + tid]; hu = s.y + s.x * hu; pu *= s.x; }
                SUMM[(size_t)pm * DM + n * 64 + tid] = (f32x2v){pu, hu}; }
            return;
        }
    }
#pragma unroll
    for (int nb = 0; nb < 4; ++nb) {
        const int ch = 16 * nb + i16, gch = n * 64 + ch;
        float c;
        if (!samp) {
            c = CIN[ch];
#pragma unroll
            for (int w = 0; w < 8; ++w) { const f32x2v s = SEG[w * 64 + ch]; if (w < wave) c = s.y + s.x * c; }
#pragma unroll
            for (int f = 0; f < 4; ++f) if (f < fq) c = Hf[nb][f] + Pf[nb][f] * c;
        } else {
            const int sq = 2 * wave + (fq >> 1);
            c = p.in[I_STH][(size_t)sq * DM + gch];
            if (fq & 1) { const float pp = (fq == 1) ? Pf[nb][0] : Pf[nb][2], hh = (fq == 1) ? Hf[nb][0] : Hf[nb][2]; c = hh + pp * c; }
        }
        bf16* hp = HP + (size_t)(pm * 256 + T0) * 2048 + gch; float hlast = 0.f;
#pragma unroll
        for (int q = 0; q < 8; ++q) { const float h = hloc[nb][q] + pc[nb][q] * c; hp[(size_t)q * 2048] = (bf16)f2bf(h); hlast = h; }
        if (!samp) { if ((pm & 15) == 15 && wave == 7 && fq == 3) p.out[OFF_HP + (size_t)(pm >> 4) * DM + gch] = hlast; }
        else if (fq & 1) p.out[OFF_HS + (size_t)(2 * wave + (fq >> 1)) * DM + gch] = hlast;
    }
}

constexpr int XL_RS = 144  , XL_BYTES = 259 * XL_RS + 16, XL_SEG = 2 * XL_BYTES, XL_CW = XL_SEG + 4096;
__device__ __forceinline__ void lru_task(const KP& p, LAS unsigned char* lds, int s, int n, int hf, int tid, int lane, int wave) {
    const bf16* ZR = (const bf16*)(p.ws + WS_R1); const bf16* Wg_t = (const bf16*)(p.ws + WS_WG); bf16* HP = (bf16*)(p.ws + WS_R3);
    typedef float f32x2v __attribute__((ext_vector_type(2)));
    LAS f32x2v* SEG = (LAS f32x2v*)(lds + XL_SEG); LAS float* CW = (LAS float*)(lds + XL_CW);
    const int i16 = lane & 15, fq = lane >> 4;
    const float* cwl = p.in[I_CLW]; const float* cbl = p.in[I_CLB];
    const size_t rowbase = (size_t)s * SEQ;
    __syncthreads();
    if (tid < 320) { const int tp = tid >> 6, c = tid & 63; CW[tid] = tp < 4 ? cwl[tp * DM + n * 64 + c] : cbl[n * 64 + c]; }
    for (int idx = tid; idx < 259 * 8; idx += NWAVES * 64) { const int row = idx >> 3, ck = idx & 7; v4u v = {0u, 0u, 0u, 0u};
        if (row >= 3) v = *(const v4u*)(ZR + (rowbase + row - 3) * 2048 + n * 64 + ck * 8);
        *(LAS v4u*)(lds + row * XL_RS + ck * 16) = v; }
    bf16x8 bR[2][2], bI[2][2]; float c0[2], c1[2], c2[2], c3[2], cbv[2], bra[2], bix[2], c8[2], cin[2];
#pragma unroll
    for (int b2 = 0; b2 < 2; ++b2) { const int ch = 16 * (2 * hf + b2) + i16, gch = n * 64 + ch;
#pragma unroll
        for (int ks = 0; ks < 2; ++ks) { bR[b2][ks] = *(const bf16x8*)(Wg_t + (size_t)(n * 64 + ch) * 64 + 8 * fq + 32 * ks); bI[b2][ks] = *(const bf16x8*)(Wg_t + (size_t)((16 + n) * 64 + ch) * 64 + 8 * fq + 32 * ks); }
        c0[b2] = cwl[gch]; c1[b2] = cwl[DM + gch]; c2[b2] = cwl[2 * DM + gch]; c3[b2] = cwl[3 * DM + gch]; cbv[b2] = cbl[gch];
        bra[b2] = p.in[I_BRA][gch]; bix[b2] = p.in[I_BIX][gch];
        const float zz = -p.in[I_LAM][gch]; c8[b2] = -8.0f * (fmaxf(zz, 0.f) + log1pf(expf(-fabsf(zz)))) * 1.4426950408889634f;
        cin[b2] = 0.f; }
    __syncthreads();
    for (int tt = 0; tt < 16; ++tt) {
        LAS unsigned char* XR = lds + (tt & 1) * XL_BYTES; LAS unsigned char* XN_ = lds + ((tt + 1) & 1) * XL_BYTES;
        v4u pf[5];
        if (tt < 15) {
#pragma unroll
            for (int k = 0; k < 5; ++k) { const int idx = tid + k * (NWAVES * 64); if (idx < 259 * 8) pf[k] = *(const v4u*)(ZR + (rowbase + 256 * (tt + 1) - 3 + (idx >> 3)) * 2048 + n * 64 + (idx & 7) * 8); } }
        bf16x8 fa[2][2];
#pragma unroll
        for (int ks = 0; ks < 2; ++ks) { const int ch0 = 32 * ks + 8 * fq; f32x4 w[4][2], bb[2];
#pragma unroll
            for (int tp = 0; tp < 4; ++tp) { w[tp][0] = *(const LAS f32x4*)(CW + tp * 64 + ch0); w[tp][1] = *(const LAS f32x4*)(CW + tp * 64 + ch0 + 4); }
            bb[0] = *(const LAS f32x4*)(CW + 256 + ch0); bb[1] = *(const LAS f32x4*)(CW + 256 + ch0 + 4);
#pragma unroll
            for (int m = 0; m < 2; ++m) { const int rb = 32 * wave + 8 * (i16 >> 2) + 4 * m + (i16 & 3); f32x4 u0 = bb[0], u1 = bb[1];
#pragma unroll
                for (int tp = 0; tp < 4; ++tp) { const v4u x = *(const LAS v4u*)(XR + (rb + tp) * XL_RS + ch0 * 2);
                    u0 += w[tp][0] * (f32x4){bflo(x.x), bfhi(x.x), bflo(x.y), bfhi(x.y)}; u1 += w[tp][1] * (f32x4){bflo(x.z), bfhi(x.z), bflo(x.w), bfhi(x.w)}; }
                v4u f; f.x = pg8::cvt_pk_bf16(u0[0], u0[1]); f.y = pg8::cvt_pk_bf16(u0[2], u0[3]); f.z = pg8::cvt_pk_bf16(u1[0], u1[1]); f.w = pg8::cvt_pk_bf16(u1[2], u1[3]);
                fa[m][ks] = __builtin_bit_cast(bf16x8, f); } }
        float hloc[2][8], pc[2][8], P8[2], H8[2];
        const int rb0 = 32 * wave + 8 * fq;
#pragma unroll
        for (int b2 = 0; b2 < 2; ++b2) { const int ch = 16 * (2 * hf + b2) + i16;
            f32x4 aR[2] = {{0.f, 0.f, 0.f, 0.f}, {0.f, 0.f, 0.f, 0.f}}, aI[2] = {{0.f, 0.f, 0.f, 0.f}, {0.f, 0.f, 0.f, 0.f}};
#pragma unroll
            for (int ks = 0; ks < 2; ++ks)
#pragma unroll
                for (int m = 0; m < 2; ++m) { aR[m] = __builtin_amdgcn_mfma_f32_16x16x32_bf16(fa[m][ks], bR[b2][ks], aR[m], 0, 0, 0); aI[m] = __builtin_amdgcn_mfma_f32_16x16x32_bf16(fa[m][ks], bI[b2][ks], aI[m], 0, 0, 0); }
            float x[11];
#pragma unroll
            for (int r = 0; r < 11; ++r) x[r] = __builtin_bit_cast(float, (unsigned)(*(const LAS unsigned short*)(XR + (rb0 + r) * XL_RS + ch * 2)) << 16);
            float hl = 0.f, P = 1.f;
#pragma unroll
            for (int q = 0; q < 8; ++q) {
                const float u = cbv[b2] + c0[b2] * x[q] + c1[b2] * x[q + 1] + c2[b2] * x[q + 2] + c3[b2] * x[q + 3];
                const float r = sigmoidf_fast(aR[q >> 2][q & 3] + bra[b2]), ig = sigmoidf_fast(aI[q >> 2][q & 3] + bix[b2]);
                const float a = __builtin_amdgcn_exp2f(r * c8[b2]);
                const float b = __builtin_amdgcn_sqrtf(fmaxf(__builtin_fmaf(-a, a, 1.0f), 0.f)) * ig * u;
                hl = __builtin_fmaf(a, hl, b); P = P * a; hloc[b2][q] = hl; pc[b2][q] = P; }
            P8[b2] = P; H8[b2] = hl; }
        float Pf[2][4], Hf[2][4];
#pragma unroll
        for (int b2 = 0; b2 < 2; ++b2)
#pragma unroll
            for (int f = 0; f < 4; ++f) { Pf[b2][f] = __shfl(P8[b2], i16 + 16 * f); Hf[b2][f] = __shfl(H8[b2], i16 + 16 * f); }
        if (fq == 0) {
#pragma unroll
            for (int b2 = 0; b2 < 2; ++b2) { float hw = 0.f, pw = 1.f;
#pragma unroll
                for (int f = 0; f < 4; ++f) { hw = __builtin_fmaf(Pf[b2][f], hw, Hf[b2][f]); pw *= Pf[b2][f]; }
                SEG[(tt & 1) * 256 + wave * 32 + 16 * b2 + i16] = (f32x2v){pw, hw}; } }
        if (tt < 15) {
#pragma unroll
            for (int k = 0; k < 5; ++k) { const int idx = tid + k * (NWAVES * 64); if (idx < 259 * 8) *(LAS v4u*)(XN_ + (idx >> 3) * XL_RS + (idx & 7) * 16) = pf[k]; } }
        LDS_WAIT(); __syncthreads();
#pragma unroll
        for (int b2 = 0; b2 < 2; ++b2) { const int ch = 16 * (2 * hf + b2) + i16, gch = n * 64 + ch;
            float c = cin[b2], call = cin[b2];
#pragma unroll
            for (int w = 0; w < 8; ++w) { const f32x2v sg = SEG[(tt & 1) * 256 + w * 32 + 16 * b2 + i16]; call = __builtin_fmaf(sg.x, call, sg.y); if (w < wave) c = __builtin_fmaf(sg.x, c, sg.y); }
            cin[b2] = call;
#pragma unroll
            for (int f = 0; f < 4; ++f) if (f < fq) c = __builtin_fmaf(Pf[b2][f], c, Hf[b2][f]);
            bf16* hp = HP + (rowbase + 256 * tt + rb0) * 2048 + gch; float hlast = 0.f;
#pragma unroll
            for (int q = 0; q < 8; ++q) { const float h = __builtin_fmaf(pc[b2][q], c, hloc[b2][q]); hp[(size_t)q * 2048] = (bf16)f2bf(h); hlast = h; }
            if (tt == 15 && wave == 7 && fq == 3) p.out[OFF_HP + (size_t)s * DM + gch] = hlast; }
    }
}

__device__ __forceinline__ v4u pool_load8(const KP& p, const bf16* ZR, int pm, int tt, int run, int ch) {
    const bool samp = (pm == STILE); v4u w = {0u, 0u, 0u, 0u};
    if (!samp) { if (256 * (pm & 15) + tt >= 0) w = *(const v4u*)(ZR + (size_t)(pm * 256 + tt) * 2048 + 1024 + ch); }
    else { const int tl = tt - 16 * run;
        if (tl < 0) { const float* s = p.in[I_STPOOL] + (size_t)(run * 15 + 15 + tl) * DM + ch; const f32x4 a = *(const f32x4*)s, b = *(const f32x4*)(s + 4);
            w.x = pk2(a[0], a[1]); w.y = pk2(a[2], a[3]); w.z = pk2(b[0], b[1]); w.w = pk2(b[2], b[3]); }
        else w = *(const v4u*)(ZR + (size_t)(MP + tt) * 2048 + 1024 + ch); }
    return w;
}
__device__ __forceinline__ void unpack8(const v4u w, float (&v)[8]) { v[0] = bflo(w.x); v[1] = bfhi(w.x); v[2] = bflo(w.y); v[3] = bfhi(w.y); v[4] = bflo(w.z); v[5] = bfhi(w.z); v[6] = bflo(w.w); v[7] = bfhi(w.w); }
template <int W> __device__ __forceinline__ void pool_unit_w(const KP& p, int pm, int g, int tid) {
    const bf16* ZR = (const bf16*)(p.ws + WS_R1); bf16* HP = (bf16*)(p.ws + WS_R3);
    const bool samp = (pm == STILE);
    const int oct = tid & 31, run = tid >> 5, ch = 256 * g + 8 * oct;
#pragma unroll 1
    for (int hf = 0; hf < 2; ++hf) {
        const int tf = 16 * run + 8 * hf;
        const int pos0 = samp ? PAST : 256 * (pm & 15) + tf;
        v4u raw[W - 1 + 8];
#pragma unroll
        for (int r = 0; r < W - 1 + 8; ++r) raw[r] = pool_load8(p, ZR, pm, tf - (W - 1) + r, run, ch);
        float s[8];
#pragma unroll
        for (int e = 0; e < 8; ++e) s[e] = 0.f;
#pragma unroll
        for (int r = 0; r < W - 1; ++r) { float v[8]; unpack8(raw[r], v);
#pragma unroll
            for (int e = 0; e < 8; ++e) s[e] += v[e]; }
#pragma unroll
        for (int i = 0; i < 8; ++i) {
            const int cnt = min(pos0 + i + 1, W); const float inv = 1.0f / (float)cnt; float o[8], v[8], vo[8]; unpack8(raw[W - 1 + i], v); unpack8(raw[i], vo);
#pragma unroll
            for (int e = 0; e < 8; ++e) { s[e] += v[e]; o[e] = s[e] * inv - v[e]; }
            v4u ow; ow.x = pk2(o[0], o[1]); ow.y = pk2(o[2], o[3]); ow.z = pk2(o[4], o[5]); ow.w = pk2(o[6], o[7]);
            *(v4u*)(HP + (size_t)(pm * 256 + tf + i) * 2048 + 1024 + ch) = ow;
#pragma unroll
            for (int e = 0; e < 8; ++e) s[e] -= vo[e];
        }
    }
}
__device__ __forceinline__ void pool_unit(const KP& p, int pm, int g, int tid) {
    if (g == 0) pool_unit_w<2>(p, pm, g, tid); else if (g == 1) pool_unit_w<4>(p, pm, g, tid); else if (g == 2) pool_unit_w<8>(p, pm, g, tid); else pool_unit_w<16>(p, pm, g, tid);
}
constexpr int PL_RS = 272;
template <int W> __device__ __forceinline__ void pool_half_w(const KP& p, LAS unsigned char* lds, int pm, int g, int half, int tid) {
    const bf16* ZR = (const bf16*)(p.ws + WS_R1); bf16* HP = (bf16*)(p.ws + WS_R3);
    const int ch0 = 256 * g + 128 * half, t0seq = 256 * (pm & 15);
    __syncthreads();
    v4u st[9];
#pragma unroll
    for (int k = 0; k < 9; ++k) { const int idx = tid + k * (NWAVES * 64), row = idx >> 4, ck = idx & 15; st[k] = (v4u){0u, 0u, 0u, 0u};
        if (idx < 271 * 16 && t0seq + row - 15 >= 0) st[k] = *(const v4u*)(ZR + (size_t)(pm * 256 + row - 15) * 2048 + 1024 + ch0 + ck * 8); }
#pragma unroll
    for (int k = 0; k < 9; ++k) { const int idx = tid + k * (NWAVES * 64); if (idx < 271 * 16) *(LAS v4u*)(lds + (idx >> 4) * PL_RS + (idx & 15) * 16) = st[k]; }
    __syncthreads();
    const int oct = tid & 15, tf = 8 * (tid >> 4), pos0 = t0seq + tf;
    v4u raw[W - 1 + 8];
#pragma unroll
    for (int r = 0; r < W - 1 + 8; ++r) raw[r] = *(const LAS v4u*)(lds + (tf - (W - 1) + r + 15) * PL_RS + oct * 16);
    float s[8];
#pragma unroll
    for (int e = 0; e < 8; ++e) s[e] = 0.f;
#pragma unroll
    for (int r = 0; r < W - 1; ++r) { float v[8]; unpack8(raw[r], v);
#pragma unroll
        for (int e = 0; e < 8; ++e) s[e] += v[e]; }
#pragma unroll
    for (int i = 0; i < 8; ++i) {
        const int cnt = min(pos0 + i + 1, W); const float inv = __builtin_amdgcn_rcpf((float)cnt); float o[8], v[8], vo[8]; unpack8(raw[W - 1 + i], v); unpack8(raw[i], vo);
#pragma unroll
        for (int e = 0; e < 8; ++e) { s[e] += v[e]; o[e] = s[e] * inv - v[e]; }
        v4u ow; ow.x = pg8::cvt_pk_bf16(o[0], o[1]); ow.y = pg8::cvt_pk_bf16(o[2], o[3]); ow.z = pg8::cvt_pk_bf16(o[4], o[5]); ow.w = pg8::cvt_pk_bf16(o[6], o[7]);
        *(v4u*)(HP + (size_t)(pm * 256 + tf + i) * 2048 + 1024 + ch0 + oct * 8) = ow;
#pragma unroll
        for (int e = 0; e < 8; ++e) s[e] -= vo[e];
    }
}
__device__ __forceinline__ void pool_half(const KP& p, LAS unsigned char* lds, int pm, int g, int half, int tid) {
    if (g == 0) pool_half_w<2>(p, lds, pm, g, half, tid); else if (g == 1) pool_half_w<4>(p, lds, pm, g, half, tid); else if (g == 2) pool_half_w<8>(p, lds, pm, g, half, tid); else pool_half_w<16>(p, lds, pm, g, half, tid);
}
__device__ __forceinline__ void state_copy(const KP& p, int gtid, int gthreads) {
    const bf16* ZR = (const bf16*)(p.ws + WS_R1);
    constexpr int N1 = NBATCH * 3 * DM, N2 = NBATCH * 15 * DM, N3 = SBATCH * 3 * DM, N4 = SBATCH * 15 * DM;
    constexpr int NT = N1 + N2 + N3 + N4;
    for (int i0 = gtid; i0 < NT; i0 += 4 * gthreads) {
        unsigned short raw[4]; float* dsts[4];
#pragma unroll
        for (int k = 0; k < 4; ++k) { const int i = i0 + k * gthreads; raw[k] = 0; dsts[k] = nullptr;
            if (i < NT) { int r = i; size_t row, col; float* dst;
                if (r < N1) { const int b = r / (3 * DM), kk = (r / DM) % 3, c = r % DM; row = (size_t)b * SEQ + SEQ - 3 + kk; col = c; dst = p.out + OFF_LCP + r; }
                else if ((r -= N1) < N2) { const int b = r / (15 * DM), kk = (r / DM) % 15, c = r % DM; row = (size_t)b * SEQ + SEQ - 15 + kk; col = 1024 + c; dst = p.out + OFF_PLP + r; }
                else if ((r -= N2) < N3) { const int b = r / (3 * DM), kk = (r / DM) % 3, c = r % DM; row = (size_t)MP + b * SSEQ + SSEQ - 3 + kk; col = c; dst = p.out + OFF_LCS + r; }
                else { r -= N3; const int b = r / (15 * DM), kk = (r / DM) % 15, c = r % DM; row = (size_t)MP + b * SSEQ + SSEQ - 15 + kk; col = 1024 + c; dst = p.out + OFF_PLS + r; }
                raw[k] = ZR[row * 2048 + col]; dsts[k] = dst; } }
#pragma unroll
        for (int k = 0; k < 4; ++k) if (dsts[k]) *dsts[k] = __builtin_bit_cast(float, (unsigned)raw[k] << 16);
    }
}

template <int MODE = 0> __device__ __forceinline__ void strip_pre(const KP& p, LAS unsigned char* lds, int pm0, int pn, int cnt, int tid, int lane, int wave) {
    const float* SSQ = (const float*)(p.ws + WS_SSQ); const bf16* XG2 = (const bf16*)(p.ws + WS_R1); const bf16* Wup_t = (const bf16*)(p.ws + WS_WUP);
    LAS float* RS = (LAS float*)(lds + RS_OFF); LAS float* ES = (LAS float*)(lds + EDGE_START_OFF); LAS float* CWL = (LAS float*)(lds + CWL_OFF);
    __syncthreads();
#pragma unroll
    for (int k = 0; k < 2; ++k) { const int idx = tid + k * (NWAVES * 64), vec = idx >> 8, col = idx & 255, oc = (col >> 7) * DFF + 128 * pn + (col & 127);
        CWL[idx] = vec < 3 ? p.in[I_CFW][(size_t)vec * DUP + oc] : p.in[I_CFB][oc]; }
    if (MODE != 2) for (int i = tid; i < cnt * 256; i += NWAVES * 64) RS[i] = row_rs(SSQ, (size_t)pm0 * 256 + i);
    ES[tid] = 0.f;
    __syncthreads();
}

__device__ __forceinline__ void strip_fix(const KP& p, int gtid, int gthreads) {
    const float* HA = (const float*)(p.ws + WS_HA); const float* HB = (const float*)(p.ws + WS_HB); bf16* ACT = (bf16*)(p.ws + WS_R2);
    const float* cw = p.in[I_CFW]; const float* cb = p.in[I_CFB];
    for (int i = gtid; i < 32 * 24 * 128; i += gthreads) {
        const int c = i & 127, sp = i >> 7, pn = sp % 24, sr = sp / 24;
        if ((sr & 3) == 0) continue;
        const float* ha = HA + (size_t)sp * 512; const float* hb = HB + (size_t)sp * 512;
        float hg[4], hv[4];
        hg[0] = ha[c]; hg[1] = ha[256 + c]; hg[2] = hb[c]; hg[3] = hb[256 + c];
        hv[0] = ha[128 + c]; hv[1] = ha[384 + c]; hv[2] = hb[128 + c]; hv[3] = hb[384 + c];
        const int og = 128 * pn + c, ov = DFF + og;
        const float g0 = cw[og], g1 = cw[DUP + og], g2 = cw[2 * DUP + og], gb = cb[og], v0 = cw[ov], v1 = cw[DUP + ov], v2 = cw[2 * DUP + ov], vb = cb[ov];
#pragma unroll
        for (int t = 0; t < 2; ++t) { const float cg = gb + g0 * hg[t] + g1 * hg[t + 1] + g2 * hg[t + 2], cv = vb + v0 * hv[t] + v1 * hv[t + 1] + v2 * hv[t + 2];
            ACT[((size_t)sr * 1024 + t) * DFF + og] = (bf16)f2bf(gelu_tanh(cg) * cv); }
    }
}

__device__ __forceinline__ void final_norm(const KP& p, int gw, int NGW, int lane) {
    const float* SSQ2 = (const float*)(p.ws + WS_SSQ2); const float* gf = p.in[I_NFIN];
    f32x4 gv[4];
#pragma unroll
    for (int j = 0; j < 4; ++j) gv[j] = *((const f32x4*)gf + lane + 64 * j);
    for (int m = gw; m < M; m += NGW) {
        const float sv = (lane < 8) ? SSQ2[(size_t)m * 8 + lane] : 0.f;
        const float rstd = 1.0f / sqrtf(wave_sum(sv) * (1.f / DM) + EPS);
        f32x4* yr = (f32x4*)(p.out + OFF_Y + (size_t)m * DM) + lane;
#pragma unroll
        for (int j = 0; j < 4; ++j) { const f32x4 v = yr[64 * j]; yr[64 * j] = v * rstd * gv[j]; }
    }
}
#ifndef MK_ONE_LAUNCH
#define MK_ONE_LAUNCH 1
#endif
#ifndef PG8_SP2
#define PG8_SP2 true
#endif
#ifndef PG8_ALIGN
#define PG8_ALIGN true
#endif
#ifndef FUSE_FINAL
#define FUSE_FINAL 1
#endif
constexpr int N_PHASES = 11;
__global__ void __launch_bounds__(NWAVES * 64, 2) mk_fwd(KP p) {
    extern __shared__ __attribute__((aligned(16))) unsigned char lds_raw[];
    LAS unsigned char* lds = (LAS unsigned char*)lds_raw;
    const int tid = threadIdx.x, lane = tid & 63, wave = __builtin_amdgcn_readfirstlane(tid >> 6);
    const int G = gridDim.x, bx = blockIdx.x, vcu = (G % 8 == 0) ? (bx % 8) * (G / 8) + bx / 8 : bx;
    volatile LAS unsigned* MISC = (volatile LAS unsigned*)(lds + MISC_OFF);
    if (tid < 32) MISC[tid] = 0u;
    __syncthreads();
    unsigned* ctl = (unsigned*)(p.ws + WS_CTL);
    const int lo = p.ph_lo, hi = p.ph_hi;
    XcdBarrier bar; bar.bar = ctl + CW_BAR; bar.x = 0; bar.st = MISC + 8;
    if (hi - lo > 1) bar = xcd_barrier_post(ctl + CW_BAR, MISC + 8);
#ifndef PH_MASK
#define PH_MASK 0xfff
#endif
#define IN(k) (((PH_MASK >> (k)) & 1) && lo <= (k) && (k) < hi)
#ifndef REP_MASK
#define REP_MASK 0
#endif
#define PH(k) if (IN(k)) for (int rep_ = 0; rep_ <= ((REP_MASK >> (k)) & 1); ++rep_)
#define REPBAR() do { if (rep_) xcd_barrier(bar); } while (0)
#define SEAM(k) do { if (IN(k) && IN((k) + 1)) xcd_barrier(bar); } while (0)
    unsigned char* ws = p.ws;
    bf16* XN = (bf16*)(ws + WS_R0); bf16* MG = (bf16*)(ws + WS_R0); bf16* ZR = (bf16*)(ws + WS_R1); bf16* XG2 = (bf16*)(ws + WS_R1);
    bf16* GT = (bf16*)(ws + WS_R2); bf16* HP = (bf16*)(ws + WS_R3); bf16* ACT = (bf16*)(ws + WS_R2);
    bf16* Win_t = (bf16*)(ws + WS_WIN); bf16* Wcat_t = (bf16*)(ws + WS_WCAT); bf16* Wout_t = (bf16*)(ws + WS_WOUT); bf16* Wup_t = (bf16*)(ws + WS_WUP); bf16* Wdn_t = (bf16*)(ws + WS_WDN);
    float* SSQ = (float*)(ws + WS_SSQ); float* SSQ2 = (float*)(ws + WS_SSQ2);
    float* Y = p.out + OFF_Y;

    PH(0) { REPBAR(); p0_prologue(p, lds, vcu, G, wave, lane); }
    SEAM(0);
    PH(1) { REPBAR();
        pg8::Gemm g{XN, Win_t, DM, DM, DM}; pg8::StaticOrder S; S.init(MP, DIN, G, bx);
        EpiZ E{ZR, GT};
        const bool wfirst = (G > 64) && bx >= 64 && (bx & 1);
        for (int su = bx; su < 48; su += G) { if (su < 32) pg8::sub_gemm<1>(lds, g, STILE, su >> 2, (su >> 1) & 1, su & 1, E); else pg8::sub_gemm<2>(lds, g, STILE, 8 + ((su - 32) >> 1), su & 1, 0, E); }
        if (wfirst) { p1_weights(p, lds, (bx - 64) * NWAVES + wave, (G - 64) * NWAVES, wave, lane); __syncthreads(); }
        pg8::gemm_phase<EpiZ, pg8::StaticOrder, PG8_ALIGN, PG8_SP2>(lds, g, S, E);
        if (G > 64) { if (bx >= 64 && !wfirst) p1_weights(p, lds, (bx - 64) * NWAVES + wave, (G - 64) * NWAVES, wave, lane); } else p1_weights(p, lds, bx * NWAVES + wave, G * NWAVES, wave, lane);
    }
    SEAM(1);
    PH(2) { REPBAR();
        state_copy(p, bx * NWAVES * 64 + tid, G * NWAVES * 64);
        for (int su = bx; su < 64; su += G) {
            const int g_ = su >> 4, q = su & 15; pg8::Gemm gw_{(const bf16*)(ws + WS_WBP) + 256 * g_, (const bf16*)(ws + WS_WPOOL) + (size_t)g_ * 65536, 256, DM, 256};
            EpiW EW{Wcat_t + 1024 + 256 * g_}; pg8::sub_gemm<1>(lds, gw_, q >> 2, 0, (q >> 1) & 1, q & 1, EW); }
        const bool pool_first = ((bx >> 3) & 1) != 0;
        if (pool_first) { for (int L = bx; L < 4 * 2 * STILE; L += G) { const int g_ = L / (2 * STILE), r = L % (2 * STILE); pool_half(p, lds, r >> 1, g_, r & 1, tid); } }
        for (int t = bx; t < NBATCH * 32; t += G) lru_task(p, lds, t >> 5, (t >> 1) & 15, t & 1, tid, lane, wave);
        for (int L = bx; L < 16 + 4; L += G) {
            if (L < 16) lru_unit<true>(p, lds, STILE, L, tid, lane, wave);
            else pool_unit(p, STILE, L - 16, tid);
        }
        if (!pool_first) { for (int L = bx; L < 4 * 2 * STILE; L += G) { const int g_ = L / (2 * STILE), r = L % (2 * STILE); pool_half(p, lds, r >> 1, g_, r & 1, tid); } }
    }
    if (IN(2) && IN(4)) xcd_barrier(bar);
    PH(4) { REPBAR();
        pg8::Gemm g{HP, Wcat_t, 2048, 2048, 2048}; pg8::StaticOrder S; S.init(MP, DM, G, bx);
        EpiBr E{GT, MG};
        pg8::gemm_phase<EpiBr, pg8::StaticOrder, PG8_ALIGN, PG8_SP2>(lds, g, S, E);
        for (int su = bx; su < 16; su += G) pg8::sub_gemm<1>(lds, g, STILE, su >> 2, (su >> 1) & 1, su & 1, E);
    }
    if (IN(4) && IN(6)) xcd_barrier(bar);
    PH(6) { REPBAR();
        pg8::Gemm g{MG, Wout_t, DM, DM, DM}; pg8::StaticOrder S; S.init(MP, DM, G, bx);
        EpiRes<false> E{p.in[I_XP], p.in[I_XS], Y, XG2, SSQ, lds};
        pg8::gemm_phase<EpiRes<false>, pg8::StaticOrder, true  , PG8_SP2>(lds, g, S, E);
        for (int su = bx; su < 16; su += G) pg8::sub_gemm<1>(lds, g, STILE, su >> 2, (su >> 1) & 1, su & 1, E);
    }
    SEAM(6);
    PH(7) { REPBAR();
        pg8::Gemm g{XG2, Wup_t, DM, DM, DM};
        { EpiUpS ES{ACT, p.in[I_CFW], p.in[I_CFB], p.in[I_STFFN], p.out + OFF_FCS, SSQ};
          for (int su = bx; su < 48; su += G) pg8::sub_gemm<2>(lds, g, STILE, su >> 1, su & 1, 0, ES); }
        for (int sidx = vcu; sidx < 768; sidx += G) {
            const int rg = sidx >> 8, v = sidx & 255, x = v >> 5, w = v & 31, pm0 = 4 * (4 * x + (w >> 3)), pn = 8 * rg + (w & 7);
            strip_pre(p, lds, pm0, pn, 4, tid, lane, wave);
            pg8::StripOrder S{pm0, pn, 4};
            EpiUp E{ACT, p.in[I_CFW], p.in[I_CFB], p.in[I_STFFN], p.out + OFF_FCP, p.out + OFF_FCS, lds, pm0, nullptr, (float*)(ws + WS_HA), (float*)(ws + WS_HB)};
            pg8::gemm_phase<EpiUp, pg8::StripOrder, true, PG8_SP2>(lds, g, S, E);
        }
    }
    SEAM(7);
    PH(8) { REPBAR(); strip_fix(p, bx * NWAVES * 64 + tid, G * NWAVES * 64); }
    SEAM(8);
    const bool fuse_final = (G == 256) && FUSE_FINAL;
    PH(9) { REPBAR();
        pg8::Gemm g{ACT, Wdn_t, DFF, DFF, DFF}; pg8::StaticOrder S; S.init(MP, DM, G, bx);
        if (fuse_final) {
            EpiFinal E{Y, XG2, p.in[I_NFIN], SSQ2, ctl + CW_PANEL, ctl + CW_BAR + XB_TMO, lds};
            pg8::gemm_phase<EpiFinal, pg8::StaticOrder, true  , PG8_SP2>(lds, g, S, E);
            for (int su = bx; su < 16; su += G) pg8::sub_gemm<1>(lds, g, STILE, su >> 2, (su >> 1) & 1, su & 1, E);
        } else {
            EpiRes<true> E{nullptr, nullptr, Y, XG2, SSQ2, lds};
            pg8::gemm_phase<EpiRes<true>, pg8::StaticOrder, true, PG8_SP2>(lds, g, S, E);
            for (int su = bx; su < 16; su += G) pg8::sub_gemm<1>(lds, g, STILE, su >> 2, (su >> 1) & 1, su & 1, E);
        }
    }
#ifndef EXP
#define EXP 0
#endif
#if EXP != 0
    if (lo == 11) {
#if EXP == 1
        pg8::Gemm g{XG2, Wup_t, DM, DM, DM};
        for (int sidx = vcu; sidx < 768; sidx += G) {
            const int rg = sidx >> 8, v = sidx & 255, x = v >> 5, w = v & 31, pm0 = 4 * (4 * x + (w >> 3)), pn = 8 * rg + (w & 7);
            pg8::StripOrder S{pm0, pn, 4}; EpiNull<true> E;
            pg8::gemm_phase<EpiNull<true>, pg8::StripOrder, true, PG8_SP2>(lds, g, S, E);
        }
#elif EXP == 2
        pg8::Gemm g{XN, Win_t, DM, DM, DM}; pg8::StaticOrder S; S.init(MP, DIN, G, bx); EpiNull<false> E;
        pg8::gemm_phase<EpiNull<false>, pg8::StaticOrder, PG8_ALIGN, PG8_SP2>(lds, g, S, E);
#elif EXP == 3
        pg8::Gemm g{XG2, Wup_t, DM, DM, DM}; pg8::StaticOrder S; S.init(MP, DUP, G, bx); EpiNull<true> E;
        pg8::gemm_phase<EpiNull<true>, pg8::StaticOrder, true, PG8_SP2>(lds, g, S, E);
#elif EXP == 5
        pg8::Gemm g{XN, Win_t, DM, DM, DM}; pg8::StaticOrder S; S.init(MP, DIN, G, bx); EpiZScratch E{HP + (size_t)bx * 65536};
        pg8::gemm_phase<EpiZScratch, pg8::StaticOrder, PG8_ALIGN, PG8_SP2>(lds, g, S, E);
#elif EXP == 6
        pg8::Gemm g{XG2, Wup_t, DM, DM, DM};
        for (int sidx = vcu; sidx < 768; sidx += G) {
            const int rg = sidx >> 8, v = sidx & 255, x = v >> 5, w = v & 31, pm0 = 4 * (4 * x + (w >> 3)), pn = 8 * rg + (w & 7);
            strip_pre(p, lds, pm0, pn, 4, tid, lane, wave);
            pg8::StripOrder S{pm0, pn, 4};
            EpiUp E{ACT, p.in[I_CFW], p.in[I_CFB], p.in[I_STFFN], p.out + OFF_FCP, p.out + OFF_FCS, lds, pm0, HP + (size_t)bx * 256 * 128, nullptr, nullptr};
            pg8::gemm_phase<EpiUp, pg8::StripOrder, true, PG8_SP2>(lds, g, S, E);
        }
#elif EXP == 7
        pg8::Gemm g{XG2, Wup_t, DM, DM, DM};
        for (int sidx = vcu; sidx < 768; sidx += G) {
            const int rg = sidx >> 8, v = sidx & 255, x = v >> 5, w = v & 31, pm0 = 4 * (4 * x + (w >> 3)), pn = 8 * rg + (w & 7);
            strip_pre(p, lds, pm0, pn, 4, tid, lane, wave);
            pg8::StripOrder S{pm0, pn, 4}; EpiNull<true> E;
            pg8::gemm_phase<EpiNull<true>, pg8::StripOrder, true, PG8_SP2>(lds, g, S, E);
        }
#elif EXP == 8 || EXP == 9
        pg8::Gemm g{XG2, Wup_t, DM, DM, DM};
        for (int sidx = vcu; sidx < 768; sidx += G) {
            const int rg = sidx >> 8, v = sidx & 255, x = v >> 5, w = v & 31, pm0 = 4 * (4 * x + (w >> 3)), pn = 8 * rg + (w & 7);
            strip_pre<EXP - 7>(p, lds, pm0, pn, 4, tid, lane, wave);
            pg8::StripOrder S{pm0, pn, 4}; EpiNull<true> E;
            pg8::gemm_phase<EpiNull<true>, pg8::StripOrder, true, PG8_SP2>(lds, g, S, E);
        }
#elif EXP == 10
        pg8::Gemm g{ACT, Wdn_t, DFF, DFF, DFF}; EpiNull<false> E;
        for (int su = bx; su < 16; su += G) pg8::sub_gemm<1>(lds, g, STILE, su >> 2, (su >> 1) & 1, su & 1, E);
#elif EXP == 11
        pg8::Gemm g{XN, Win_t, DM, DM, DM}; EpiNull<false> E;
        for (int su = bx; su < 64; su += G) pg8::sub_gemm<1>(lds, g, STILE, su >> 2, (su >> 1) & 1, su & 1, E);
#elif EXP == 12
        for (int t = bx; t < NBATCH * 32; t += G) lru_task(p, lds, t >> 5, (t >> 1) & 15, t & 1, tid, lane, wave);
#elif EXP == 13
        for (int L = bx + 16; L < 16 + NTILE * 4; L += G) { const int r = L - 16; pool_unit(p, r >> 2, r & 3, tid); }
#elif EXP == 4
        pg8::Gemm g{ACT, Wdn_t, DFF, DFF, DFF}; pg8::StaticOrder S; S.init(MP, DM, G, bx); EpiNull<false> E;
        pg8::gemm_phase<EpiNull<false>, pg8::StaticOrder, true, PG8_SP2>(lds, g, S, E);
#endif
    }
#endif
    if (!fuse_final) { SEAM(9);
        PH(10) { REPBAR(); final_norm(p, vcu * NWAVES + wave, G * NWAVES, lane); } }
#undef IN
#undef SEAM
}

extern "C" void kernel_launch(void* const* d_in, const int* in_sizes, int n_in, void* d_out, int out_size, void* d_ws, size_t ws_size, hipStream_t stream) {
    static int grid = 0;
    if (grid == 0) {
        if (n_in != 26 || in_sizes[0] != MP * DM || (size_t)out_size != OUT_TOTAL || ws_size < WS_END) {
            fprintf(stderr, "kernel_launch: unexpected shapes: n_in %d in0 %d out %d ws %zu (need %zu)\n", n_in, n_in > 0 ? in_sizes[0] : -1, out_size, ws_size, (size_t)WS_END); grid = -1; return; }
        int dev = 0, cus = 0, per_cu = 0;
        if (hipGetDevice(&dev) != hipSuccess || hipDeviceGetAttribute(&cus, hipDeviceAttributeMultiprocessorCount, dev) != hipSuccess) { fprintf(stderr, "kernel_launch: device query failed\n"); grid = -1; return; }
        if (hipFuncSetAttribute((const void*)mk_fwd, hipFuncAttributeMaxDynamicSharedMemorySize, LDS_BYTES) != hipSuccess) { fprintf(stderr, "kernel_launch: hipFuncSetAttribute failed\n"); grid = -1; return; }
        if (hipOccupancyMaxActiveBlocksPerMultiprocessor(&per_cu, (const void*)mk_fwd, NWAVES * 64, LDS_BYTES) != hipSuccess || per_cu < 1) {
            fprintf(stderr, "kernel_launch: occupancy query reports %d blocks per CU\n", per_cu); (void)hipGetLastError(); per_cu = 1; }
        grid = cus;
        fprintf(stderr, "kernel_launch: grid %d (cus %d, occupancy %d/CU)\n", grid, cus, per_cu);
    }
    if (grid < 0) return;
    if (hipMemsetAsync((char*)d_ws + WS_CTL, 0, CTL_ZERO_BYTES, stream) != hipSuccess) { fprintf(stderr, "kernel_launch: memset failed\n"); return; }
    KP a{};
    for (int i = 0; i < 26; ++i) a.in[i] = (const float*)d_in[i];
    a.out = (float*)d_out; a.ws = (unsigned char*)d_ws;
#if MK_ONE_LAUNCH
    a.ph_lo = 0; a.ph_hi = N_PHASES;
    hipLaunchKernelGGL(mk_fwd, dim3(grid), dim3(NWAVES * 64), LDS_BYTES, stream, a);
#else
#ifndef PROBE_PHASE
#define PROBE_PHASE -1
#endif
    { const int phs[10] = {0, 1, 2, 4, 6, 7, 8, 9, 10, 11};
      for (int i = 0; i < 10; ++i) { if (phs[i] == 10 && FUSE_FINAL) continue; if (phs[i] == 11 && EXP == 0) continue; const int k = phs[i]; a.ph_lo = k; a.ph_hi = k + 1;
          for (int rep = 0; rep < (k == PROBE_PHASE ? 2 : 1); ++rep) hipLaunchKernelGGL(mk_fwd, dim3(grid), dim3(NWAVES * 64), LDS_BYTES, stream, a); } }
#endif
    const hipError_t le = hipPeekAtLastError();
    if (le != hipSuccess) fprintf(stderr, "kernel_launch: launch failed: %s\n", hipGetErrorName(le));
}
```

Measured before the change: 1.311 ms.

## Tweak final epilogue layout, batch tile loads, rebalance phase-2 work, drop experiment code

The final-norm epilogue switches to an unpermuted accumulator layout, so each lane reads the residual as two 8-byte pieces and writes output columns 16 apart. The gain-vector load is hoisted ahead of the cross-block spin-wait so its latency overlaps the wait. The global-to-LDS tile loads in the pool and LRU tasks are unrolled into five register-buffered loads issued before any LDS store, to raise memory-level parallelism. In phase 2, the pool-weight sub-GEMMs and sample pool units are offset to different block ranges so they no longer pile onto the same low-numbered blocks. Probe and experiment scaffolding (EXP, PH_MASK, REP_MASK, scratch epilogues) is removed.

```diff
diff --git a/kernel.hip b/kernel.hip
--- a/kernel.hip
+++ b/kernel.hip
@@ -437,25 +437,28 @@
     return 1.0f / sqrtf((((a[0] + a[1]) + (a[2] + a[3])) + ((b[0] + b[1]) + (b[2] + b[3]))) * (1.f / DM) + EPS);
 }
 struct EpiFinal {
-    static constexpr bool PERM = true, AMAP = false, MID = false;
+    static constexpr bool PERM = false  , AMAP = false, MID = false;
     float* Y; const bf16* X1B; const float* gf; float* XS; unsigned* cnt; unsigned* tmo; LAS unsigned char* lx;
     template <int NA, int NB> __device__ __forceinline__ void run(f32x4 (&acc)[NA][NB][4][2], const Unit& u, int rowoff, int coloff, int wr, int wc, int fr, int fq) const {
         LAS float* P = (LAS float*)(lx + RS_OFF); LAS float* S = P + 2048;
         int tid = threadIdx.x, pm_ = u.pm, pn_ = u.pn, fr_ = fr, fq_ = fq, wr_ = wr, wc_ = wc;
         asm volatile("" : "+v"(tid), "+s"(pm_), "+s"(pn_), "+v"(fr_), "+v"(fq_), "+s"(wr_), "+s"(wc_));
         const int wid = tid >> 6, lane = tid & 63;
-        const int lrow0 = rowoff + wr_ * 64 + fr_, col0 = pn_ * 256 + coloff + wc_ * 32 + 8 * fq_, bj0 = coloff >> 7;
+        const int lrow0 = rowoff + wr_ * 64 + fr_, col0 = pn_ * 256 + coloff + wc_ * 32 + 4 * fq_, bj0 = coloff >> 7;
 #pragma unroll
         for (int ai = 0; ai < NA; ++ai)
 #pragma unroll
             for (int m = 0; m < 4; ++m) { const int lrow = lrow0 + ai * 128 + m * 16; const size_t row = (size_t)pm_ * 256 + lrow;
 #pragma unroll
                 for (int bj = 0; bj < NB; ++bj) { const size_t off = row * 1024 + col0 + bj * 128;
-                    { const v4u w = *(const v4u*)(X1B + off); acc[ai][bj][m][0] += (f32x4){bflo(w.x), bfhi(w.x), bflo(w.y), bfhi(w.y)}; acc[ai][bj][m][1] += (f32x4){bflo(w.z), bfhi(w.z), bflo(w.w), bfhi(w.w)}; }
+                    { const v2u w0 = *(const v2u*)(X1B + off), w1 = *(const v2u*)(X1B + off + 16); acc[ai][bj][m][0] += (f32x4){bflo(w0.x), bfhi(w0.x), bflo(w0.y), bfhi(w0.y)}; acc[ai][bj][m][1] += (f32x4){bflo(w1.x), bfhi(w1.x), bflo(w1.y), bfhi(w1.y)}; }
                     const f32x4 v0 = acc[ai][bj][m][0], v1 = acc[ai][bj][m][1];
                     float s = (v0[0] * v0[0] + v0[1] * v0[1]) + (v0[2] * v0[2] + v0[3] * v0[3]) + (v1[0] * v1[0] + v1[1] * v1[1]) + (v1[2] * v1[2] + v1[3] * v1[3]);
                     s += __shfl_xor(s, 16); s += __shfl_xor(s, 32);
                     if (fq_ == 0) P[lrow * 8 + (bj0 + bj) * 4 + wc_] = s; } }
+        f32x4 gg[NB][2];
+#pragma unroll
+        for (int bj = 0; bj < NB; ++bj) { gg[bj][0] = *(const f32x4*)(gf + col0 + bj * 128); gg[bj][1] = *(const f32x4*)(gf + col0 + bj * 128 + 16); }
         asm volatile("s_waitcnt lgkmcnt(0)" ::: "memory"); __builtin_amdgcn_s_barrier(); asm volatile("" ::: "memory");
         constexpr int RPW = (NA == 2) ? 32 : 16;
         const int nslot = (NA == 2) ? 4 : 8, slot = (NA == 2) ? pn_ : 2 * pn_ + bj0;
@@ -463,6 +466,7 @@
         float* xs = XS + (size_t)pm_ * 2048;
         if (lane < RPW) { const LAS float* pp = P + prow * 8 + (NA == 2 ? 0 : bj0 * 4); float t = (pp[0] + pp[1]) + (pp[2] + pp[3]); if (NA == 2) t += (pp[4] + pp[5]) + (pp[6] + pp[7]);
             __hip_atomic_store(xs + slot * 256 + prow, t, __ATOMIC_RELAXED, __HIP_MEMORY_SCOPE_AGENT); }
+        {
         asm volatile("s_waitcnt vmcnt(0)" ::: "memory");
         unsigned* c = cnt + 32 * ((NA == 2) ? pm_ : (STILE + (rowoff >> 7)));
         if (lane == 0) __hip_atomic_fetch_add(c, 1u, __ATOMIC_RELAXED, __HIP_MEMORY_SCOPE_AGENT);
@@ -470,22 +474,20 @@
             while ((unsigned)__builtin_amdgcn_readfirstlane(__hip_atomic_load(c, __ATOMIC_RELAXED, __HIP_MEMORY_SCOPE_AGENT)) < want) {
                 __builtin_amdgcn_s_sleep(1);
                 if ((++sp & 255u) == 0u) { if (__builtin_amdgcn_readfirstlane(__hip_atomic_load(tmo, __ATOMIC_RELAXED, __HIP_MEMORY_SCOPE_AGENT)) != 0u) break; if (sp > (1u << 20)) { if (lane == 0) atomicAdd(tmo, 1u); break; } } } }
+        }
         asm volatile("s_waitcnt vmcnt(0) lgkmcnt(0)" ::: "memory"); __builtin_amdgcn_s_barrier(); asm volatile("" ::: "memory");
         if (lane < RPW) { float t = 0.f;
 #pragma unroll
             for (int k = 0; k < 8; ++k) if (k < nslot) t += __hip_atomic_load(xs + k * 256 + prow, __ATOMIC_RELAXED, __HIP_MEMORY_SCOPE_AGENT);
             S[prow] = 1.0f / sqrtf(t * (1.f / DM) + EPS); }
         asm volatile("s_waitcnt lgkmcnt(0)" ::: "memory"); __builtin_amdgcn_s_barrier(); asm volatile("" ::: "memory");
-        f32x4 gg[NB][2];
-#pragma unroll
-        for (int bj = 0; bj < NB; ++bj) { gg[bj][0] = *(const f32x4*)(gf + col0 + bj * 128); gg[bj][1] = *(const f32x4*)(gf + col0 + bj * 128 + 4); }
 #pragma unroll
         for (int ai = 0; ai < NA; ++ai)
 #pragma unroll
             for (int m = 0; m < 4; ++m) { const int lrow = lrow0 + ai * 128 + m * 16; const size_t row = (size_t)pm_ * 256 + lrow; const float rs = S[lrow];
 #pragma unroll
                 for (int bj = 0; bj < NB; ++bj) { const size_t off = row * 1024 + col0 + bj * 128;
-                    *(f32x4*)(Y + off) = acc[ai][bj][m][0] * rs * gg[bj][0]; *(f32x4*)(Y + off + 4) = acc[ai][bj][m][1] * rs * gg[bj][1]; } }
+                    *(f32x4*)(Y + off) = acc[ai][bj][m][0] * rs * gg[bj][0]; *(f32x4*)(Y + off + 16) = acc[ai][bj][m][1] * rs * gg[bj][1]; } }
     }
 };
 struct EpiW {
@@ -501,32 +503,6 @@
                 for (int bj = 0; bj < NB; ++bj) { const f32x4 v0 = acc[ai][bj][m][0], v1 = acc[ai][bj][m][1];
                     v4u w; w.x = pg8::cvt_pk_bf16(v0[0], v0[1]); w.y = pg8::cvt_pk_bf16(v0[2], v0[3]); w.z = pg8::cvt_pk_bf16(v1[0], v1[1]); w.w = pg8::cvt_pk_bf16(v1[2], v1[3]);
                     *(v4u*)(O + (size_t)(row0 + ai * 128 + m * 16) * 2048 + col0 + bj * 128) = w; }
-    }
-};
-template <bool AM> struct EpiNull {
-    static constexpr bool PERM = true, AMAP = AM, MID = false;
-    template <int NA, int NB> __device__ __forceinline__ void run(f32x4 (&acc)[NA][NB][4][2], const Unit&, int, int, int, int, int, int) const {
-#pragma unroll
-        for (int ai = 0; ai < NA; ++ai)
-#pragma unroll
-            for (int bj = 0; bj < NB; ++bj)
-#pragma unroll
-                for (int m = 0; m < 4; ++m) { asm volatile("" :: "v"(acc[ai][bj][m][0]), "v"(acc[ai][bj][m][1])); }
-    }
-};
-struct EpiZScratch {
-    static constexpr bool PERM = true, AMAP = false, MID = false;
-    bf16* scr;
-    template <int NA, int NB> __device__ __forceinline__ void run(f32x4 (&acc)[NA][NB][4][2], const Unit& u, int rowoff, int coloff, int wr, int wc, int fr, int fq) const {
-        const int row0 = wr * 64 + fr, col0 = wc * 32 + 8 * fq;
-#pragma unroll
-        for (int ai = 0; ai < NA; ++ai)
-#pragma unroll
-            for (int m = 0; m < 4; ++m) { bf16* rowp = scr + (size_t)(row0 + ai * 128 + m * 16) * 256 + col0;
-#pragma unroll
-                for (int bj = 0; bj < NB; ++bj) { f32x4 v0 = acc[ai][bj][m][0], v1 = acc[ai][bj][m][1];
-                    v4u w; w.x = pg8::cvt_pk_bf16(v0[0], v0[1]); w.y = pg8::cvt_pk_bf16(v0[2], v0[3]); w.z = pg8::cvt_pk_bf16(v1[0], v1[1]); w.w = pg8::cvt_pk_bf16(v1[2], v1[3]);
-                    *(v4u*)(rowp + bj * 128) = w; } }
     }
 };
 struct EpiUpS {
@@ -565,7 +541,7 @@
 };
 struct EpiUp {
     static constexpr bool PERM = true, AMAP = true, MID = false;
-    bf16* ACT; const float* cw; const float* cb; const float* stf; float* ofp; float* ofs; LAS unsigned char* lx; int pm0; bf16* scr; float* HA; float* HB;
+    bf16* ACT; const float* cw; const float* cb; const float* stf; float* ofp; float* ofs; LAS unsigned char* lx; int pm0; float* HA; float* HB;
     template <int NA, int NB> __device__ __forceinline__ void run(f32x4 (&acc)[NA][NB][4][2], const Unit& u, int, int, int wr, int wc, int fr, int fq) const {
         int pm_ = u.pm, pn_ = u.pn, fr_ = fr, fq_ = fq; asm volatile("" : "+s"(pm_), "+s"(pn_), "+v"(fr_), "+v"(fq_));
         const bool samp = (pm_ == STILE); const int j = pm_ - pm0;
@@ -576,7 +552,7 @@
         const LAS float* Ein = (const LAS float*)(lx + (wr == 0 ? (j == 0 ? EDGE_START_OFF : EDGE_PREV_OFF + 2048 * (j & 1)) : EDGE_MID_OFF));
         LAS float* Eout = (LAS float*)(lx + (wr == 0 ? EDGE_MID_OFF : EDGE_PREV_OFF + 2048 * ((j + 1) & 1)));
         const int seq = samp ? (8 * wr + (fr_ >> 1)) : (pm_ >> 4);
-        const bool lastp = (!samp) && !scr && ((pm_ & 15) == 15) && wr == 1 && fr_ == 15;
+        const bool lastp = (!samp) && ((pm_ & 15) == 15) && wr == 1 && fr_ == 15;
         if (!samp && fr_ == 15) {
 #pragma unroll
             for (int n = 0; n < 2; ++n)
@@ -584,8 +560,7 @@
                 for (int bj = 0; bj < 2; ++bj) { const int cc = bj * 128 + cbase + 4 * n;
                     *(LAS f32x4*)(Eout + cc) = acc[1][bj][2][n] * rs[6]; *(LAS f32x4*)(Eout + 256 + cc) = acc[1][bj][3][n] * rs[7]; } }
         asm volatile("s_waitcnt lgkmcnt(0)" ::: "memory"); __builtin_amdgcn_s_barrier(); asm volatile("" ::: "memory");
-        const size_t astr = scr ? 128 : DFF;
-        bf16* ap = scr ? scr + (size_t)(128 * wr + 8 * fr_) * 128 + cbase : ACT + (size_t)(pm_ * 256 + 128 * wr + 8 * fr_) * DFF + gcol;
+        bf16* ap = ACT + (size_t)(pm_ * 256 + 128 * wr + 8 * fr_) * DFF + gcol;
 #pragma unroll
         for (int n = 0; n < 2; ++n) {
             f32x4 gc[8];
@@ -601,8 +576,8 @@
                 if (!samp) {
                     if (fr_ == 0) { hm2 = *(const LAS f32x4*)(Ein + cc); hm1 = *(const LAS f32x4*)(Ein + 256 + cc); }
                     if (lastp) { *(f32x4*)(ofp + (size_t)(seq * 2 + 0) * DUP + oc) = h6; *(f32x4*)(ofp + (size_t)(seq * 2 + 1) * DUP + oc) = h7; }
-                    if (j == 3 && wr == 1 && fr_ == 15 && !scr) { float* ha = HA + ((size_t)((pm0 >> 2) + 1) * 24 + pn_) * 512 + cc; *(f32x4*)ha = h6; *(f32x4*)(ha + 256) = h7; }
-                    if (j == 0 && wr == 0 && fr_ == 0 && !scr) { float* hb = HB + ((size_t)(pm0 >> 2) * 24 + pn_) * 512 + cc; *(f32x4*)hb = acc[0][bj][0][n] * rs[0]; *(f32x4*)(hb + 256) = acc[0][bj][1][n] * rs[1]; }
+                    if (j == 3 && wr == 1 && fr_ == 15) { float* ha = HA + ((size_t)((pm0 >> 2) + 1) * 24 + pn_) * 512 + cc; *(f32x4*)ha = h6; *(f32x4*)(ha + 256) = h7; }
+                    if (j == 0 && wr == 0 && fr_ == 0) { float* hb = HB + ((size_t)(pm0 >> 2) * 24 + pn_) * 512 + cc; *(f32x4*)hb = acc[0][bj][0][n] * rs[0]; *(f32x4*)(hb + 256) = acc[0][bj][1][n] * rs[1]; }
                 } else {
                     if (!(fr_ & 1)) { hm2 = *(const f32x4*)(stf + (size_t)(seq * 2 + 0) * DUP + oc); hm1 = *(const f32x4*)(stf + (size_t)(seq * 2 + 1) * DUP + oc); }
                     else { *(f32x4*)(ofs + (size_t)(seq * 2 + 0) * DUP + oc) = h6; *(f32x4*)(ofs + (size_t)(seq * 2 + 1) * DUP + oc) = h7; }
@@ -618,7 +593,7 @@
 #pragma unroll
                         for (int e = 0; e < 4; ++e) a[e] = gelu_tanh(gc[q][e]) * c[e];
                         v2u w; w.x = pg8::cvt_pk_bf16(a[0], a[1]); w.y = pg8::cvt_pk_bf16(a[2], a[3]);
-                        *(v2u*)(ap + (size_t)q * astr + 4 * n) = w; }
+                        *(v2u*)(ap + (size_t)q * DFF + 4 * n) = w; }
                 }
             }
         }
@@ -712,15 +687,18 @@
     LAS unsigned char* XR = lds + XR_OFF; LAS f32x2v* SEG = (LAS f32x2v*)(lds + SEG_OFF); LAS float* CIN = (LAS float*)(lds + CIN_OFF);
     const int t0 = samp ? 0 : 256 * (pm & 15);
     __syncthreads();
-    for (int idx = tid; idx < 304 * 8; idx += NWAVES * 64) {
-        const int row = idx >> 3, ck = idx & 7, g = row / 19, k = row - g * 19, tt = 16 * g + k - 3;
-        v4u v = {0u, 0u, 0u, 0u};
-        if (!samp) { if (t0 + tt >= 0) v = *(const v4u*)(ZR + (size_t)(pm * 256 + tt) * 2048 + n * 64 + ck * 8); }
-        else if (k < 3) { const float* s = p.in[I_STLC] + (size_t)(g * 3 + k) * DM + n * 64 + ck * 8; const f32x4 a = *(const f32x4*)s, b = *(const f32x4*)(s + 4);
-            v.x = pk2(a[0], a[1]); v.y = pk2(a[2], a[3]); v.z = pk2(b[0], b[1]); v.w = pk2(b[2], b[3]); }
-        else v = *(const v4u*)(ZR + (size_t)(MP + 16 * g + k - 3) * 2048 + n * 64 + ck * 8);
-        *(LAS v4u*)(XR + row * 128 + ck * 16) = v;
-    }
+    { v4u sv[5];
+#pragma unroll
+      for (int kk = 0; kk < 5; ++kk) { const int idx = tid + kk * (NWAVES * 64), row = idx >> 3, ck = idx & 7, g = row / 19, k = row - g * 19, tt = 16 * g + k - 3;
+          v4u v = {0u, 0u, 0u, 0u};
+          if (idx < 304 * 8) {
+              if (!samp) { if (t0 + tt >= 0) v = *(const v4u*)(ZR + (size_t)(pm * 256 + tt) * 2048 + n * 64 + ck * 8); }
+              else if (k < 3) { const float* s = p.in[I_STLC] + (size_t)(g * 3 + k) * DM + n * 64 + ck * 8; const f32x4 a = *(const f32x4*)s, b = *(const f32x4*)(s + 4);
+                  v.x = pk2(a[0], a[1]); v.y = pk2(a[2], a[3]); v.z = pk2(b[0], b[1]); v.w = pk2(b[2], b[3]); }
+              else v = *(const v4u*)(ZR + (size_t)(MP + 16 * g + k - 3) * 2048 + n * 64 + ck * 8); }
+          sv[kk] = v; }
+#pragma unroll
+      for (int kk = 0; kk < 5; ++kk) { const int idx = tid + kk * (NWAVES * 64); if (idx < 304 * 8) *(LAS v4u*)(XR + (idx >> 3) * 128 + (idx & 7) * 16) = sv[kk]; } }
     if (FINAL && !samp && tid < 64) {
         const int npre = pm & 15; f32x2v sv[15];
 #pragma unroll
@@ -838,9 +816,12 @@
     const size_t rowbase = (size_t)s * SEQ;
     __syncthreads();
     if (tid < 320) { const int tp = tid >> 6, c = tid & 63; CW[tid] = tp < 4 ? cwl[tp * DM + n * 64 + c] : cbl[n * 64 + c]; }
-    for (int idx = tid; idx < 259 * 8; idx += NWAVES * 64) { const int row = idx >> 3, ck = idx & 7; v4u v = {0u, 0u, 0u, 0u};
-        if (row >= 3) v = *(const v4u*)(ZR + (rowbase + row - 3) * 2048 + n * 64 + ck * 8);
-        *(LAS v4u*)(lds + row * XL_RS + ck * 16) = v; }
+    { v4u f0[5];
+#pragma unroll
+      for (int k = 0; k < 5; ++k) { const int idx = tid + k * (NWAVES * 64), row = idx >> 3, ck = idx & 7; f0[k] = (v4u){0u, 0u, 0u, 0u};
+          if (idx < 259 * 8 && row >= 3) f0[k] = *(const v4u*)(ZR + (rowbase + row - 3) * 2048 + n * 64 + ck * 8); }
+#pragma unroll
+      for (int k = 0; k < 5; ++k) { const int idx = tid + k * (NWAVES * 64); if (idx < 259 * 8) *(LAS v4u*)(lds + (idx >> 3) * XL_RS + (idx & 7) * 16) = f0[k]; } }
     bf16x8 bR[2][2], bI[2][2]; float c0[2], c1[2], c2[2], c3[2], cbv[2], bra[2], bix[2], c8[2], cin[2];
 #pragma unroll
     for (int b2 = 0; b2 < 2; ++b2) { const int ch = 16 * (2 * hf + b2) + i16, gch = n * 64 + ch;
@@ -1020,14 +1001,14 @@
     }
 }
 
-template <int MODE = 0> __device__ __forceinline__ void strip_pre(const KP& p, LAS unsigned char* lds, int pm0, int pn, int cnt, int tid, int lane, int wave) {
+__device__ __forceinline__ void strip_pre(const KP& p, LAS unsigned char* lds, int pm0, int pn, int cnt, int tid, int lane, int wave) {
     const float* SSQ = (const float*)(p.ws + WS_SSQ); const bf16* XG2 = (const bf16*)(p.ws + WS_R1); const bf16* Wup_t = (const bf16*)(p.ws + WS_WUP);
     LAS float* RS = (LAS float*)(lds + RS_OFF); LAS float* ES = (LAS float*)(lds + EDGE_START_OFF); LAS float* CWL = (LAS float*)(lds + CWL_OFF);
     __syncthreads();
 #pragma unroll
     for (int k = 0; k < 2; ++k) { const int idx = tid + k * (NWAVES * 64), vec = idx >> 8, col = idx & 255, oc = (col >> 7) * DFF + 128 * pn + (col & 127);
         CWL[idx] = vec < 3 ? p.in[I_CFW][(size_t)vec * DUP + oc] : p.in[I_CFB][oc]; }
-    if (MODE != 2) for (int i = tid; i < cnt * 256; i += NWAVES * 64) RS[i] = row_rs(SSQ, (size_t)pm0 * 256 + i);
+    for (int i = tid; i < cnt * 256; i += NWAVES * 64) RS[i] = row_rs(SSQ, (size_t)pm0 * 256 + i);
     ES[tid] = 0.f;
     __syncthreads();
 }
@@ -1088,15 +1069,8 @@
     const int lo = p.ph_lo, hi = p.ph_hi;
     XcdBarrier bar; bar.bar = ctl + CW_BAR; bar.x = 0; bar.st = MISC + 8;
     if (hi - lo > 1) bar = xcd_barrier_post(ctl + CW_BAR, MISC + 8);
-#ifndef PH_MASK
-#define PH_MASK 0xfff
-#endif
-#define IN(k) (((PH_MASK >> (k)) & 1) && lo <= (k) && (k) < hi)
-#ifndef REP_MASK
-#define REP_MASK 0
-#endif
-#define PH(k) if (IN(k)) for (int rep_ = 0; rep_ <= ((REP_MASK >> (k)) & 1); ++rep_)
-#define REPBAR() do { if (rep_) xcd_barrier(bar); } while (0)
+#define IN(k) (lo <= (k) && (k) < hi)
+#define PH(k) if (IN(k))
 #define SEAM(k) do { if (IN(k) && IN((k) + 1)) xcd_barrier(bar); } while (0)
     unsigned char* ws = p.ws;
     bf16* XN = (bf16*)(ws + WS_R0); bf16* MG = (bf16*)(ws + WS_R0); bf16* ZR = (bf16*)(ws + WS_R1); bf16* XG2 = (bf16*)(ws + WS_R1);
@@ -1105,9 +1079,9 @@
     float* SSQ = (float*)(ws + WS_SSQ); float* SSQ2 = (float*)(ws + WS_SSQ2);
     float* Y = p.out + OFF_Y;
 
-    PH(0) { REPBAR(); p0_prologue(p, lds, vcu, G, wave, lane); }
+    PH(0) { p0_prologue(p, lds, vcu, G, wave, lane); }
     SEAM(0);
-    PH(1) { REPBAR();
+    PH(1) {
         pg8::Gemm g{XN, Win_t, DM, DM, DM}; pg8::StaticOrder S; S.init(MP, DIN, G, bx);
         EpiZ E{ZR, GT};
         const bool wfirst = (G > 64) && bx >= 64 && (bx & 1);
@@ -1117,36 +1091,34 @@
         if (G > 64) { if (bx >= 64 && !wfirst) p1_weights(p, lds, (bx - 64) * NWAVES + wave, (G - 64) * NWAVES, wave, lane); } else p1_weights(p, lds, bx * NWAVES + wave, G * NWAVES, wave, lane);
     }
     SEAM(1);
-    PH(2) { REPBAR();
+    PH(2) {
         state_copy(p, bx * NWAVES * 64 + tid, G * NWAVES * 64);
-        for (int su = bx; su < 64; su += G) {
+        for (int su = (bx >= 64 ? bx - 64 : bx + G - 64); su < 64; su += G) {
             const int g_ = su >> 4, q = su & 15; pg8::Gemm gw_{(const bf16*)(ws + WS_WBP) + 256 * g_, (const bf16*)(ws + WS_WPOOL) + (size_t)g_ * 65536, 256, DM, 256};
             EpiW EW{Wcat_t + 1024 + 256 * g_}; pg8::sub_gemm<1>(lds, gw_, q >> 2, 0, (q >> 1) & 1, q & 1, EW); }
         const bool pool_first = ((bx >> 3) & 1) != 0;
         if (pool_first) { for (int L = bx; L < 4 * 2 * STILE; L += G) { const int g_ = L / (2 * STILE), r = L % (2 * STILE); pool_half(p, lds, r >> 1, g_, r & 1, tid); } }
         for (int t = bx; t < NBATCH * 32; t += G) lru_task(p, lds, t >> 5, (t >> 1) & 15, t & 1, tid, lane, wave);
-        for (int L = bx; L < 16 + 4; L += G) {
-            if (L < 16) lru_unit<true>(p, lds, STILE, L, tid, lane, wave);
-            else pool_unit(p, STILE, L - 16, tid);
-        }
+        for (int L = bx; L < 16; L += G) lru_unit<true>(p, lds, STILE, L, tid, lane, wave);
+        for (int L = (bx >= 128 ? bx - 128 : bx + G - 128); L < 4; L += G) pool_unit(p, STILE, L, tid);
         if (!pool_first) { for (int L = bx; L < 4 * 2 * STILE; L += G) { const int g_ = L / (2 * STILE), r = L % (2 * STILE); pool_half(p, lds, r >> 1, g_, r & 1, tid); } }
     }
     if (IN(2) && IN(4)) xcd_barrier(bar);
-    PH(4) { REPBAR();
+    PH(4) {
         pg8::Gemm g{HP, Wcat_t, 2048, 2048, 2048}; pg8::StaticOrder S; S.init(MP, DM, G, bx);
         EpiBr E{GT, MG};
         pg8::gemm_phase<EpiBr, pg8::StaticOrder, PG8_ALIGN, PG8_SP2>(lds, g, S, E);
         for (int su = bx; su < 16; su += G) pg8::sub_gemm<1>(lds, g, STILE, su >> 2, (su >> 1) & 1, su & 1, E);
     }
     if (IN(4) && IN(6)) xcd_barrier(bar);
-    PH(6) { REPBAR();
+    PH(6) {
         pg8::Gemm g{MG, Wout_t, DM, DM, DM}; pg8::StaticOrder S; S.init(MP, DM, G, bx);
         EpiRes<false> E{p.in[I_XP], p.in[I_XS], Y, XG2, SSQ, lds};
         pg8::gemm_phase<EpiRes<false>, pg8::StaticOrder, true  , PG8_SP2>(lds, g, S, E);
         for (int su = bx; su < 16; su += G) pg8::sub_gemm<1>(lds, g, STILE, su >> 2, (su >> 1) & 1, su & 1, E);
     }
     SEAM(6);
-    PH(7) { REPBAR();
+    PH(7) {
         pg8::Gemm g{XG2, Wup_t, DM, DM, DM};
         { EpiUpS ES{ACT, p.in[I_CFW], p.in[I_CFB], p.in[I_STFFN], p.out + OFF_FCS, SSQ};
           for (int su = bx; su < 48; su += G) pg8::sub_gemm<2>(lds, g, STILE, su >> 1, su & 1, 0, ES); }
@@ -1154,15 +1126,15 @@
             const int rg = sidx >> 8, v = sidx & 255, x = v >> 5, w = v & 31, pm0 = 4 * (4 * x + (w >> 3)), pn = 8 * rg + (w & 7);
             strip_pre(p, lds, pm0, pn, 4, tid, lane, wave);
             pg8::StripOrder S{pm0, pn, 4};
-            EpiUp E{ACT, p.in[I_CFW], p.in[I_CFB], p.in[I_STFFN], p.out + OFF_FCP, p.out + OFF_FCS, lds, pm0, nullptr, (float*)(ws + WS_HA), (float*)(ws + WS_HB)};
+            EpiUp E{ACT, p.in[I_CFW], p.in[I_CFB], p.in[I_STFFN], p.out + OFF_FCP, p.out + OFF_FCS, lds, pm0, (float*)(ws + WS_HA), (float*)(ws + WS_HB)};
             pg8::gemm_phase<EpiUp, pg8::StripOrder, true, PG8_SP2>(lds, g, S, E);
         }
     }
     SEAM(7);
-    PH(8) { REPBAR(); strip_fix(p, bx * NWAVES * 64 + tid, G * NWAVES * 64); }
+    PH(8) { strip_fix(p, bx * NWAVES * 64 + tid, G * NWAVES * 64); }
     SEAM(8);
     const bool fuse_final = (G == 256) && FUSE_FINAL;
-    PH(9) { REPBAR();
+    PH(9) {
         pg8::Gemm g{ACT, Wdn_t, DFF, DFF, DFF}; pg8::StaticOrder S; S.init(MP, DM, G, bx);
         if (fuse_final) {
             EpiFinal E{Y, XG2, p.in[I_NFIN], SSQ2, ctl + CW_PANEL, ctl + CW_BAR + XB_TMO, lds};
@@ -1174,70 +1146,8 @@
             for (int su = bx; su < 16; su += G) pg8::sub_gemm<1>(lds, g, STILE, su >> 2, (su >> 1) & 1, su & 1, E);
         }
     }
-#ifndef EXP
-#define EXP 0
-#endif
-#if EXP != 0
-    if (lo == 11) {
-#if EXP == 1
-        pg8::Gemm g{XG2, Wup_t, DM, DM, DM};
-        for (int sidx = vcu; sidx < 768; sidx += G) {
-            const int rg = sidx >> 8, v = sidx & 255, x = v >> 5, w = v & 31, pm0 = 4 * (4 * x + (w >> 3)), pn = 8 * rg + (w & 7);
-            pg8::StripOrder S{pm0, pn, 4}; EpiNull<true> E;
-            pg8::gemm_phase<EpiNull<true>, pg8::StripOrder, true, PG8_SP2>(lds, g, S, E);
-        }
-#elif EXP == 2
-        pg8::Gemm g{XN, Win_t, DM, DM, DM}; pg8::StaticOrder S; S.init(MP, DIN, G, bx); EpiNull<false> E;
-        pg8::gemm_phase<EpiNull<false>, pg8::StaticOrder, PG8_ALIGN, PG8_SP2>(lds, g, S, E);
-#elif EXP == 3
-        pg8::Gemm g{XG2, Wup_t, DM, DM, DM}; pg8::StaticOrder S; S.init(MP, DUP, G, bx); EpiNull<true> E;
-        pg8::gemm_phase<EpiNull<true>, pg8::StaticOrder, true, PG8_SP2>(lds, g, S, E);
-#elif EXP == 5
-        pg8::Gemm g{XN, Win_t, DM, DM, DM}; pg8::StaticOrder S; S.init(MP, DIN, G, bx); EpiZScratch E{HP + (size_t)bx * 65536};
-        pg8::gemm_phase<EpiZScratch, pg8::StaticOrder, PG8_ALIGN, PG8_SP2>(lds, g, S, E);
-#elif EXP == 6
-        pg8::Gemm g{XG2, Wup_t, DM, DM, DM};
-        for (int sidx = vcu; sidx < 768; sidx += G) {
-            const int rg = sidx >> 8, v = sidx & 255, x = v >> 5, w = v & 31, pm0 = 4 * (4 * x + (w >> 3)), pn = 8 * rg + (w & 7);
-            strip_pre(p, lds, pm0, pn, 4, tid, lane, wave);
-            pg8::StripOrder S{pm0, pn, 4};
-            EpiUp E{ACT, p.in[I_CFW], p.in[I_CFB], p.in[I_STFFN], p.out + OFF_FCP, p.out + OFF_FCS, lds, pm0, HP + (size_t)bx * 256 * 128, nullptr, nullptr};
-            pg8::gemm_phase<EpiUp, pg8::StripOrder, true, PG8_SP2>(lds, g, S, E);
-        }
-#elif EXP == 7
-        pg8::Gemm g{XG2, Wup_t, DM, DM, DM};
-        for (int sidx = vcu; sidx < 768; sidx += G) {
-            const int rg = sidx >> 8, v = sidx & 255, x = v >> 5, w = v & 31, pm0 = 4 * (4 * x + (w >> 3)), pn = 8 * rg + (w & 7);
-            strip_pre(p, lds, pm0, pn, 4, tid, lane, wave);
-            pg8::StripOrder S{pm0, pn, 4}; EpiNull<true> E;
-            pg8::gemm_phase<EpiNull<true>, pg8::StripOrder, true, PG8_SP2>(lds, g, S, E);
-        }
-#elif EXP == 8 || EXP == 9
-        pg8::Gemm g{XG2, Wup_t, DM, DM, DM};
-        for (int sidx = vcu; sidx < 768; sidx += G) {
-            const int rg = sidx >> 8, v = sidx & 255, x = v >> 5, w = v & 31, pm0 = 4 * (4 * x + (w >> 3)), pn = 8 * rg + (w & 7);
-            strip_pre<EXP - 7>(p, lds, pm0, pn, 4, tid, lane, wave);
-            pg8::StripOrder S{pm0, pn, 4}; EpiNull<true> E;
-            pg8::gemm_phase<EpiNull<true>, pg8::StripOrder, true, PG8_SP2>(lds, g, S, E);
-        }
-#elif EXP == 10
-        pg8::Gemm g{ACT, Wdn_t, DFF, DFF, DFF}; EpiNull<false> E;
-        for (int su = bx; su < 16; su += G) pg8::sub_gemm<1>(lds, g, STILE, su >> 2, (su >> 1) & 1, su & 1, E);
-#elif EXP == 11
-        pg8::Gemm g{XN, Win_t, DM, DM, DM}; EpiNull<false> E;
-        for (int su = bx; su < 64; su += G) pg8::sub_gemm<1>(lds, g, STILE, su >> 2, (su >> 1) & 1, su & 1, E);
-#elif EXP == 12
-        for (int t = bx; t < NBATCH * 32; t += G) lru_task(p, lds, t >> 5, (t >> 1) & 15, t & 1, tid, lane, wave);
-#elif EXP == 13
-        for (int L = bx + 16; L < 16 + NTILE * 4; L += G) { const int r = L - 16; pool_unit(p, r >> 2, r & 3, tid); }
-#elif EXP == 4
-        pg8::Gemm g{ACT, Wdn_t, DFF, DFF, DFF}; pg8::StaticOrder S; S.init(MP, DM, G, bx); EpiNull<false> E;
-        pg8::gemm_phase<EpiNull<false>, pg8::StaticOrder, true, PG8_SP2>(lds, g, S, E);
-#endif
-    }
-#endif
     if (!fuse_final) { SEAM(9);
-        PH(10) { REPBAR(); final_norm(p, vcu * NWAVES + wave, G * NWAVES, lane); } }
+        PH(10) { final_norm(p, vcu * NWAVES + wave, G * NWAVES, lane); } }
 #undef IN
 #undef SEAM
 }
@@ -1264,12 +1174,8 @@
     a.ph_lo = 0; a.ph_hi = N_PHASES;
     hipLaunchKernelGGL(mk_fwd, dim3(grid), dim3(NWAVES * 64), LDS_BYTES, stream, a);
 #else
-#ifndef PROBE_PHASE
-#define PROBE_PHASE -1
-#endif
-    { const int phs[10] = {0, 1, 2, 4, 6, 7, 8, 9, 10, 11};
-      for (int i = 0; i < 10; ++i) { if (phs[i] == 10 && FUSE_FINAL) continue; if (phs[i] == 11 && EXP == 0) continue; const int k = phs[i]; a.ph_lo = k; a.ph_hi = k + 1;
-          for (int rep = 0; rep < (k == PROBE_PHASE ? 2 : 1); ++rep) hipLaunchKernelGGL(mk_fwd, dim3(grid), dim3(NWAVES * 64), LDS_BYTES, stream, a); } }
+    { const int phs[9] = {0, 1, 2, 4, 6, 7, 8, 9, 10};
+      for (int i = 0; i < 9; ++i) { if (phs[i] == 10 && FUSE_FINAL) continue; a.ph_lo = phs[i]; a.ph_hi = phs[i] + 1; hipLaunchKernelGGL(mk_fwd, dim3(grid), dim3(NWAVES * 64), LDS_BYTES, stream, a); } }
 #endif
     const hipError_t le = hipPeekAtLastError();
     if (le != hipSuccess) fprintf(stderr, "kernel_launch: launch failed: %s\n", hipGetErrorName(le));
```

Result: no change. 1.304 ms, median of 2 (-0.5%).
